# Kernel optimization log

Measured on AMD Instinct MI355X. Metric: run time of the kernel, lower is better.

Reference implementation:

```python
"""Two-layer bidirectional hybrid encoder trunk (Griffin-style parallel gated branches).

Each layer: h = RMSNorm(x); one combined input projection of h is split among
  A) differential attention (8 heads, QK-norm, partial rotary, non-causal),
  B) Conformer convolution module (GLU -> centred depthwise conv w=31 -> LayerNorm -> swish),
  C) FNet Fourier mixing (real part of 2-D DFT over (positions, group channels), 4 groups).
Each branch is projected to D_MODEL, branches are merged with per-channel sigmoid gates
computed from h, then one output projection; residual add. Then pre-RMSNorm SwiGLU FFN.

Input x: (BATCH, SEQ, D_MODEL) float32. Output: (BATCH, SEQ, D_MODEL).
"""
import math
import jax, jax.numpy as jnp
from jax import lax

D_MODEL = 1024
BATCH = 2
SEQ = 8192
DEPTH = 2

N_HEADS_A = 8
D_COMP_A = 32
D_V_A = 2 * D_COMP_A
WIDTH_A = N_HEADS_A * D_V_A
ROPE_DIMS = D_COMP_A // 4
ROPE_THETA = 500000.0
Q_BLOCK = 128
WIDTH_B = 512
CONV_WIDTH = 31
N_GROUPS_C = 4
GROUP_C = 128
WIDTH_C = N_GROUPS_C * GROUP_C
N_BRANCH = 3
IN_WIDTH = 3 * WIDTH_A + 2 * WIDTH_B + WIDTH_C
D_FF = -(-8 * D_MODEL // (3 * 256)) * 256
EPS = 1e-6


def rmsnorm(x, g):
    xf = x.astype(jnp.float32)
    y = xf * lax.rsqrt(jnp.mean(xf * xf, axis=-1, keepdims=True) + EPS)
    return (y * g.astype(jnp.float32)).astype(x.dtype)


def layernorm(x, g, b):
    xf = x.astype(jnp.float32)
    mu = jnp.mean(xf, axis=-1, keepdims=True)
    var = jnp.mean(jnp.square(xf - mu), axis=-1, keepdims=True)
    y = (xf - mu) * lax.rsqrt(var + EPS)
    return (y * g.astype(jnp.float32) + b.astype(jnp.float32)).astype(x.dtype)


def rope_tables(seq):
    pos = jnp.arange(seq, dtype=jnp.float32)
    inv = 1.0 / (ROPE_THETA ** (jnp.arange(0, ROPE_DIMS, 2, dtype=jnp.float32) / ROPE_DIMS))
    ang = pos[:, None] * inv[None, :]
    return jnp.cos(ang), jnp.sin(ang)


def apply_partial_rope(t, cos, sin):
    half = ROPE_DIMS // 2
    c = cos[None, :, None, None, :].astype(t.dtype)
    s = sin[None, :, None, None, :].astype(t.dtype)
    r1 = t[..., :half]
    r2 = t[..., half:ROPE_DIMS]
    rest = t[..., ROPE_DIMS:]
    return jnp.concatenate([r1 * c - r2 * s, r2 * c + r1 * s, rest], axis=-1)


def diff_attention(q, k, v, lam):
    b, s = q.shape[0], q.shape[1]
    nb = s // Q_BLOCK
    qb = q.reshape(b, nb, Q_BLOCK, N_HEADS_A, 2, D_COMP_A).transpose(1, 0, 2, 3, 4, 5)
    vf = v.astype(jnp.float32)
    scale = D_COMP_A ** -0.5

    def block(qi):
        sc = jnp.einsum('bqhcd,bkhcd->bhcqk', qi, k,
                        preferred_element_type=jnp.float32) * scale
        p = jax.nn.softmax(sc, axis=-1)
        w = p[:, :, 0] - lam * p[:, :, 1]
        return jnp.einsum('bhqk,bkhe->bqhe', w, vf)

    out = lax.map(block, qb)
    return out.transpose(1, 0, 2, 3, 4).reshape(b, s, N_HEADS_A, D_V_A).astype(v.dtype)


def setup_inputs(seed: int = 0) -> dict:
    key = jax.random.key(seed)
    ks = jax.random.split(key, 24)
    f32 = jnp.float32
    L, D = DEPTH, D_MODEL

    def nrm(k, shape, scale):
        return jax.random.normal(k, shape, f32) * scale

    return {
        'x': nrm(ks[0], (BATCH, SEQ, D), 1.0),
        'norm1_g': 1.0 + nrm(ks[1], (L, D), 0.02),
        'w_in': nrm(ks[2], (L, D, IN_WIDTH), D ** -0.5),
        'qnorm_g': 1.0 + nrm(ks[3], (L, D_COMP_A), 0.02),
        'knorm_g': 1.0 + nrm(ks[4], (L, D_COMP_A), 0.02),
        'lambda_q1': nrm(ks[5], (L, D_COMP_A), 0.1),
        'lambda_k1': nrm(ks[6], (L, D_COMP_A), 0.1),
        'lambda_q2': nrm(ks[7], (L, D_COMP_A), 0.1),
        'lambda_k2': nrm(ks[8], (L, D_COMP_A), 0.1),
        'subln_g': 1.0 + nrm(ks[9], (L, D_V_A), 0.02),
        'w_proj_a': nrm(ks[10], (L, WIDTH_A, D), WIDTH_A ** -0.5),
        'conv_w': nrm(ks[11], (L, CONV_WIDTH, WIDTH_B), CONV_WIDTH ** -0.5),
        'conv_b': nrm(ks[12], (L, WIDTH_B), 0.02),
        'conv_ln_g': 1.0 + nrm(ks[13], (L, WIDTH_B), 0.02),
        'conv_ln_b': nrm(ks[14], (L, WIDTH_B), 0.02),
        'w_proj_b': nrm(ks[15], (L, WIDTH_B, D), WIDTH_B ** -0.5),
        'w_proj_c': nrm(ks[16], (L, WIDTH_C, D), WIDTH_C ** -0.5),
        'w_gate': nrm(ks[17], (L, D, N_BRANCH * D), D ** -0.5),
        'b_gate': nrm(ks[18], (L, N_BRANCH * D), 0.02),
        'w_out': nrm(ks[19], (L, D, D), D ** -0.5),
        'norm2_g': 1.0 + nrm(ks[20], (L, D), 0.02),
        'w_ffn_in': nrm(ks[21], (L, D, 2 * D_FF), D ** -0.5),
        'w_ffn_out': nrm(ks[22], (L, D_FF, D), D_FF ** -0.5),
    }


def reference(x, norm1_g, w_in, qnorm_g, knorm_g, lambda_q1, lambda_k1, lambda_q2, lambda_k2,
              subln_g, w_proj_a, conv_w, conv_b, conv_ln_g, conv_ln_b, w_proj_b, w_proj_c,
              w_gate, b_gate, w_out, norm2_g, w_ffn_in, w_ffn_out):
    b, s, d = x.shape
    cos, sin = rope_tables(s)
    for l in range(DEPTH):
        h = rmsnorm(x, norm1_g[l])
        u = h @ w_in[l]
        o = 0
        q = u[..., o:o + WIDTH_A].reshape(b, s, N_HEADS_A, 2, D_COMP_A); o += WIDTH_A
        k = u[..., o:o + WIDTH_A].reshape(b, s, N_HEADS_A, 2, D_COMP_A); o += WIDTH_A
        v = u[..., o:o + WIDTH_A].reshape(b, s, N_HEADS_A, D_V_A); o += WIDTH_A
        glu_in = u[..., o:o + 2 * WIDTH_B]; o += 2 * WIDTH_B
        four_in = u[..., o:o + WIDTH_C]

        q = apply_partial_rope(rmsnorm(q, qnorm_g[l]), cos, sin)
        k = apply_partial_rope(rmsnorm(k, knorm_g[l]), cos, sin)
        lam_init = 0.8 - 0.6 * math.exp(-0.3 * l)
        lam = (jnp.exp(jnp.sum(lambda_q1[l].astype(jnp.float32) * lambda_k1[l].astype(jnp.float32)))
               - jnp.exp(jnp.sum(lambda_q2[l].astype(jnp.float32) * lambda_k2[l].astype(jnp.float32)))
               + lam_init)
        att = diff_attention(q, k, v, lam)
        att = rmsnorm(att, subln_g[l]) * (1.0 - lam_init)
        y_a = att.reshape(b, s, WIDTH_A) @ w_proj_a[l]

        ga, gb = jnp.split(glu_in, 2, axis=-1)
        g = ga * jax.nn.sigmoid(gb)
        cv = lax.conv_general_dilated(
            g, conv_w[l].reshape(CONV_WIDTH, 1, WIDTH_B), window_strides=(1,),
            padding=[((CONV_WIDTH - 1) // 2, (CONV_WIDTH - 1) // 2)],
            dimension_numbers=('NWC', 'WIO', 'NWC'), feature_group_count=WIDTH_B)
        cv = layernorm(cv + conv_b[l], conv_ln_g[l], conv_ln_b[l])
        y_b = jax.nn.silu(cv) @ w_proj_b[l]

        fc = four_in.astype(jnp.float32).reshape(b, s, N_GROUPS_C, GROUP_C)
        fr = jnp.fft.fft2(fc, axes=(1, 3), norm='ortho').real.astype(x.dtype)
        y_c = fr.reshape(b, s, WIDTH_C) @ w_proj_c[l]

        gates = jax.nn.sigmoid(h @ w_gate[l] + b_gate[l]).reshape(b, s, N_BRANCH, d)
        merged = gates[:, :, 0] * y_a + gates[:, :, 1] * y_b + gates[:, :, 2] * y_c
        x = x + merged @ w_out[l]

        h2 = rmsnorm(x, norm2_g[l])
        f_gate, f_up = jnp.split(h2 @ w_ffn_in[l], 2, axis=-1)
        x = x + (jax.nn.silu(f_gate) * f_up) @ w_ffn_out[l]
    return x
```

## Files before the change

kernel.hip:

```cpp
#include <hip/hip_runtime.h>
#include <hip/hip_cooperative_groups.h>
#include <cstdio>
#include <cstdint>
namespace cg = cooperative_groups;

#ifndef PHMASK
#define PHMASK 0xFFFF
#endif
#define PHON(b) ((PHMASK >> (b)) & 1)
#ifndef FAST_GEMM
#define FAST_GEMM 1
#endif
#ifndef FAST_ATTN
#define FAST_ATTN 1
#endif
#ifndef MK_ONE_LAUNCH
#define MK_ONE_LAUNCH 1
#endif

#define LAS __attribute__((address_space(3)))
typedef unsigned short bf16_t;
typedef short bf16x8 __attribute__((ext_vector_type(8)));
typedef float f32x4 __attribute__((ext_vector_type(4)));
typedef float f32x2 __attribute__((ext_vector_type(2)));
typedef unsigned u32x4 __attribute__((ext_vector_type(4)));
typedef unsigned u32x2 __attribute__((ext_vector_type(2)));
typedef __bf16 bf16x2_t __attribute__((ext_vector_type(2)));

constexpr int BATCH = 2, SEQ = 8192, DM = 1024, M = BATCH * SEQ, DEPTH = 2;
constexpr int NH = 8, DFF = 2816, CONVW = 31;
constexpr int NIN = 3072, NGATE = 3072, KMRG = 1536, NF1 = 2 * DFF;
constexpr int UP = 2560;
constexpr int AP = 1536;
constexpr float EPS = 1e-6f;
constexpr float QSCALE = 0.17677669529663687f * 1.4426950408889634f;
constexpr int NTHREADS = 512, NWAVES = 8;
constexpr int LDS_BYTES = 147456;
constexpr int NPHASE = 8;

constexpr size_t MiB = 1u << 20;
constexpr size_t WS_ROPE = 0;
constexpr size_t WS_TW = 256 * 1024;
constexpr size_t WS_BAR = 512 * 1024;
constexpr size_t WS_SSQA = 1 * MiB;
constexpr size_t WS_SSQB = 2 * MiB;
constexpr size_t WS_WIN = 4 * MiB;
constexpr size_t WS_WG = 10 * MiB;
constexpr size_t WS_WM = 16 * MiB;
constexpr size_t WS_WO = 19 * MiB;
constexpr size_t WS_WF1 = 21 * MiB;
constexpr size_t WS_WF2 = 32 * MiB;
constexpr size_t WS_WF2B = 248 * MiB;
constexpr size_t WS_XB = 40 * MiB;
constexpr size_t WS_ABUF = 72 * MiB;
constexpr size_t WS_U = 120 * MiB;
constexpr size_t WS_MRG = WS_U;
constexpr size_t WS_GATE = 200 * MiB;
constexpr size_t WS_END = 254 * MiB;

__device__ __forceinline__ unsigned pk2(float lo, float hi) { f32x2 v = {lo, hi}; bf16x2_t b = __builtin_convertvector(v, bf16x2_t); return __builtin_bit_cast(unsigned, b); }
__device__ __forceinline__ float bflo(unsigned u) { return __uint_as_float(u << 16); }
__device__ __forceinline__ float bfhi(unsigned u) { return __uint_as_float(u & 0xffff0000u); }
__device__ __forceinline__ float bf1(bf16_t h) { return __uint_as_float((unsigned)h << 16); }
__device__ __forceinline__ bf16_t f2bf(float f) { return (bf16_t)(pk2(f, 0.f) & 0xffffu); }
__device__ __forceinline__ void store8(bf16_t* p, f32x4 a, f32x4 b) { u32x4 w; w.x = pk2(a[0], a[1]); w.y = pk2(a[2], a[3]); w.z = pk2(b[0], b[1]); w.w = pk2(b[2], b[3]); *(__attribute__((address_space(1))) u32x4*)p = w; }
__device__ __forceinline__ void load8(const bf16_t* p, f32x4& a, f32x4& b) { const u32x4 w = *(const __attribute__((address_space(1))) u32x4*)p; a = (f32x4){bflo(w.x), bfhi(w.x), bflo(w.y), bfhi(w.y)}; b = (f32x4){bflo(w.z), bfhi(w.z), bflo(w.w), bfhi(w.w)}; }
__device__ __forceinline__ float sigmoidf_(float x) { return __builtin_amdgcn_rcpf(1.f + __builtin_amdgcn_exp2f(-1.4426950408889634f * x)); }
__device__ __forceinline__ float row_rstd(const float* ssq, int r) {
    const f32x4* p = (const f32x4*)(ssq + (size_t)r * 16); const f32x4 a = p[0], b = p[1], c = p[2], d = p[3];
    const float s = ((a[0] + a[1]) + (a[2] + a[3])) + ((b[0] + b[1]) + (b[2] + b[3])) + ((c[0] + c[1]) + (c[2] + c[3])) + ((d[0] + d[1]) + (d[2] + d[3]));
    return __builtin_amdgcn_rsqf(s * (1.f / 1024.f) + EPS);
}
__device__ __forceinline__ float wave_sum(float v) {
#pragma unroll
    for (int o = 1; o < 64; o <<= 1) v += __shfl_xor(v, o);
    return v;
}
#define LDS_WAIT() asm volatile("s_waitcnt lgkmcnt(0)" ::: "memory")
__device__ __forceinline__ int my_tid(int w) {
    int l; asm volatile("v_mbcnt_lo_u32_b32 %0, -1, 0\n\tv_mbcnt_hi_u32_b32 %0, -1, %0" : "=v"(l) : "s"(w));
    return w * 64 + l;
}

constexpr int BM = 256, NXCD = 8, WGM = 2;
#define P1_WGM 4
struct Unit { int pm, pn, half; };
struct Gemm { const bf16_t* A; const bf16_t* Bt; int M, N, K; };
__device__ __forceinline__ int perm32(int rho) { const int n = rho >> 4, i = rho & 15; return 8 * (i >> 2) + 4 * n + (i & 3); }
template <int WGM_, int ROT_ = 0> struct StaticOrderT {
    static constexpr bool HALVES = false;
    int nM, nN, nwg, G, c;
    __device__ __forceinline__ void init(int M_, int N_, int G_, int c_) { nM = M_ / BM; nN = N_ / BM; nwg = nM * nN; G = G_; c = c_; }
    __device__ __forceinline__ void map(int wgid, Unit& u) const {
        { const int q = nwg / NXCD, r = nwg % NXCD, xcd = wgid % NXCD, off = wgid / NXCD; wgid = (xcd < r ? xcd * (q + 1) : r * (q + 1) + (xcd - r) * q) + off; }
        const int nig = WGM_ * nN, gid = wgid / nig, fm = gid * WGM_, gsz = (nM - fm) < WGM_ ? (nM - fm) : WGM_;
        u.pm = fm + ((wgid % nig) % gsz); u.pn = (wgid % nig) / gsz; if constexpr (ROT_ != 0) { u.pn += ROT_ * (gid & 1); if (u.pn >= nN) u.pn -= nN; }
    }
    __device__ __forceinline__ bool next(int i, Unit& u) const {
        const long L = (long)i * G + c; if (L >= nwg) return false;
        u.half = 0;
        int wgid = (int)L; { const int q = nwg / NXCD, r = nwg % NXCD, xcd = wgid % NXCD, off = wgid / NXCD; wgid = (xcd < r ? xcd * (q + 1) : r * (q + 1) + (xcd - r) * q) + off; }
        const int nig = WGM_ * nN, gid = wgid / nig, fm = gid * WGM_, gsz = (nM - fm) < WGM_ ? (nM - fm) : WGM_;
        u.pm = fm + ((wgid % nig) % gsz); u.pn = (wgid % nig) / gsz; if constexpr (ROT_ != 0) { u.pn += ROT_ * (gid & 1); if (u.pn >= nN) u.pn -= nN; } return true;
    }
};
using StaticOrder = StaticOrderT<WGM>;

struct TailHalfOrder : StaticOrder {
    static constexpr bool HALVES = true;
    __device__ __forceinline__ bool next(int i, Unit& u) const {
        const int rem = nwg % G, full = nwg / G;
        const bool tail = (2 * rem == G) && (i == full);
        const int L = tail ? full * G + (c % rem) : i * G + c;
        if (L >= nwg) return false;
        int pm_, pn_;
        { int wgid = L; const int q = nwg / NXCD, r = nwg % NXCD, xcd = wgid % NXCD, off = wgid / NXCD; wgid = (xcd < r ? xcd * (q + 1) : r * (q + 1) + (xcd - r) * q) + off;
          const int nig = WGM * nN, gid = wgid / nig, fm = gid * WGM, gsz = (nM - fm) < WGM ? (nM - fm) : WGM; pm_ = fm + ((wgid % nig) % gsz); pn_ = (wgid % nig) / gsz; }
        u.pm = pm_; u.pn = pn_; u.half = tail ? 1 + c / rem : 0; return true;
    }
};

#define FOR_AI_M _Pragma("unroll") for (int ai = 0; ai < 2; ++ai) _Pragma("unroll") for (int m = 0; m < 4; ++m)

template <class Epi>
__device__ __forceinline__ void gemm_phase_simple(LAS unsigned char* lds, const Gemm g, const StaticOrder& S, const Epi& E, int wv) {
    int tid = my_tid(wv);
    const int wid = __builtin_amdgcn_readfirstlane(tid >> 6), lane = tid & 63, wr = wid >> 2, wc = wid & 3, fr = lane & 15, fq = lane >> 4;
    const int K = g.K;
    Unit u;
    for (int i = 0; S.next(i, u); ++i) {
        f32x4 acc[2][2][4][2];
#pragma unroll
        for (int a = 0; a < 2; ++a)
#pragma unroll
            for (int b = 0; b < 2; ++b)
#pragma unroll
                for (int m = 0; m < 4; ++m)
#pragma unroll
                    for (int n = 0; n < 2; ++n) acc[a][b][m][n] = (f32x4){0.f, 0.f, 0.f, 0.f};
        const bf16_t* Ab = g.A + (size_t)(u.pm * BM + wr * 64 + fr) * K + fq * 8;
        const bf16_t* Bb = g.Bt + (size_t)(u.pn * BM + wc * 32) * K + fq * 8;
        const int p0 = perm32(fr), p1 = perm32(16 + fr);
        for (int k0 = 0; k0 < K; k0 += 32) {
            if constexpr (Epi::MID_K > 0) { if (k0 > 0 && (k0 % Epi::MID_K) == 0) E.mid(acc, u, k0 / Epi::MID_K - 1, wr, wc, fr, fq); }
            bf16x8 a[2][4], b[2][2];
#pragma unroll
            for (int ai = 0; ai < 2; ++ai)
#pragma unroll
                for (int m = 0; m < 4; ++m) a[ai][m] = *(const bf16x8*)(Ab + (size_t)(ai * 128 + m * 16) * K + k0);
#pragma unroll
            for (int bj = 0; bj < 2; ++bj) { b[bj][0] = *(const bf16x8*)(Bb + (size_t)(bj * 128 + p0) * K + k0); b[bj][1] = *(const bf16x8*)(Bb + (size_t)(bj * 128 + p1) * K + k0); }
#pragma unroll
            for (int ai = 0; ai < 2; ++ai)
#pragma unroll
                for (int bj = 0; bj < 2; ++bj)
#pragma unroll
                    for (int m = 0; m < 4; ++m)
#pragma unroll
                        for (int n = 0; n < 2; ++n) acc[ai][bj][m][n] = __builtin_amdgcn_mfma_f32_16x16x32_bf16(b[bj][n], a[ai][m], acc[ai][bj][m][n], 0, 0, 0);
        }
        LAS float* rtab = (LAS float*)(lds + 131072);
        if constexpr (Epi::NEED_RSTD) { __syncthreads(); if (tid < 256) rtab[tid] = row_rstd(E.ssq, u.pm * BM + tid); __syncthreads(); }
        E(acc, u, wr, wc, fr, fq, rtab);
    }
}

constexpr int BK = 64, HALF = 128, HTB = HALF * BK * 2, STAGE_BYTES = 8 * HTB;
__host__ __device__ __forceinline__ int lds_byte(int r, int c) { const int st = (r >> 4) * 2 + (c >> 5), rr = r & 15, cc = c & 31, ob = rr * 64 + cc * 2; return st * 1024 + (ob ^ (((ob >> 9) & 1) << 5)); }
__host__ __device__ __forceinline__ void stage_rc(int b, int& R, int& C) { const int st = b / 1024, sb = b % 1024, swz = sb ^ (((sb >> 9) & 1) << 5); R = (st >> 1) * 16 + swz / 64; C = (st & 1) * 32 + (swz % 64) / 2; }
template <class Epi, class Sched, bool ALIGN_EPI = false, bool SP2 = false>
__device__ __forceinline__ void gemm_phase(LAS unsigned char* lds, const Gemm g, const Sched& S, const Epi& E, int wv) {
    int tid = my_tid(wv);
    const int wid = __builtin_amdgcn_readfirstlane(tid >> 6), lane = tid & 63, wr = wid >> 2, wc = wid & 3, fr = lane & 15, fq = lane >> 4;
    const int K = g.K, nt = K / BK;
    unsigned voffA[2], voffB[2];
#pragma unroll
    for (int i = 0; i < 2; ++i) { int R, C; stage_rc(tid * 16 + i * 8192, R, C); const int Rb = (R & ~31) + perm32(R & 31);
        voffA[i] = (unsigned)(R * K + C) * 2u; voffB[i] = (unsigned)(Rb * K + C) * 2u; }
    const size_t kstep = (size_t)(BK * 2);
    const size_t hstep = (size_t)HALF * K * 2;
    const size_t tstep = 2 * hstep;
    const unsigned ldsw = (unsigned)wid * 1024u;
    const int aoff = lds_byte(wr * 64 + fr, fq * 8), boff = lds_byte(wc * 32 + fr, fq * 8);
#define PG8_SA(b, h) (((b) * 2 + (h)) * HTB)
#define PG8_SB(b, h) ((4 + (b) * 2 + (h)) * HTB)
#define PG8_STAGE(bufoff, gbase, voff) do { _Pragma("unroll") for (int _i = 0; _i < 2; ++_i) \
        __builtin_amdgcn_global_load_lds((const unsigned*)((const char*)(gbase) + (voff)[_i]), (LAS unsigned*)(lds + (bufoff) + ldsw + _i * 8192), 16, 0, 0); } while (0)
#define PG8_LDA(dst, b, h) do { _Pragma("unroll") for (int m = 0; m < 4; ++m) _Pragma("unroll") for (int k = 0; k < 2; ++k) dst[m][k] = *(const LAS bf16x8*)(lds + PG8_SA(b, h) + aoff + m * 2048 + k * 1024); } while (0)
#define PG8_LDB(dst, b, h) do { _Pragma("unroll") for (int n = 0; n < 2; ++n) _Pragma("unroll") for (int k = 0; k < 2; ++k) dst[n][k] = *(const LAS bf16x8*)(lds + PG8_SB(b, h) + boff + n * 2048 + k * 1024); } while (0)
#define PG8_MMA(ai, bj, At, Bt) do { __builtin_amdgcn_s_setprio(1); _Pragma("unroll") for (int m = 0; m < 4; ++m) _Pragma("unroll") for (int n = 0; n < 2; ++n) _Pragma("unroll") for (int k = 0; k < 2; ++k) \
        acc[ai][bj][m][n] = __builtin_amdgcn_mfma_f32_16x16x32_bf16(Bt[n][k], At[m][k], acc[ai][bj][m][n], 0, 0, 0); __builtin_amdgcn_s_setprio(0); } while (0)
#define PG8_WAIT_V(n) asm volatile("s_waitcnt vmcnt(" #n ")" ::: "memory")
#define PG8_WAIT_L(n) asm volatile("s_waitcnt lgkmcnt(" #n ")" ::: "memory")
#define PG8_BAR __builtin_amdgcn_s_barrier()
#define PG8_SCHED __builtin_amdgcn_sched_barrier(0)
    Unit cur, nxt; int ui = 0;
    if (!S.next(0, cur)) return;
    f32x4 acc[2][2][4][2];
#pragma unroll
    for (int a = 0; a < 2; ++a)
#pragma unroll
        for (int b = 0; b < 2; ++b)
#pragma unroll
            for (int m = 0; m < 4; ++m)
#pragma unroll
                for (int n = 0; n < 2; ++n) acc[a][b][m][n] = (f32x4){0.f, 0.f, 0.f, 0.f};
    bf16x8 At[4][2], B0[2][2], B1[2][2];
    const char* cA = (const char*)g.A + (size_t)cur.pm * tstep; const char* cB = (const char*)g.Bt + (size_t)cur.pn * tstep;
    if constexpr (SP2) {
        PG8_STAGE(PG8_SB(0, 0), cB, voffB); PG8_STAGE(PG8_SB(0, 1), cB + hstep, voffB); PG8_STAGE(PG8_SA(0, 0), cA, voffA); PG8_STAGE(PG8_SA(0, 1), cA + hstep, voffA);
        if (wr == 1) PG8_BAR;
        PG8_WAIT_V(2); PG8_BAR;
        PG8_STAGE(PG8_SB(1, 0), cB + kstep, voffB); PG8_STAGE(PG8_SA(1, 0), cA + kstep, voffA); PG8_STAGE(PG8_SB(1, 1), cB + hstep + kstep, voffB);
        PG8_WAIT_V(6); PG8_BAR;
    } else {
        PG8_STAGE(PG8_SB(0, 0), cB, voffB); PG8_STAGE(PG8_SA(0, 0), cA, voffA); PG8_STAGE(PG8_SB(0, 1), cB + hstep, voffB); PG8_STAGE(PG8_SA(0, 1), cA + hstep, voffA);
        if (wr == 1) PG8_BAR;
        PG8_WAIT_V(4); PG8_BAR;
        PG8_STAGE(PG8_SB(1, 0), cB + kstep, voffB); PG8_STAGE(PG8_SA(1, 0), cA + kstep, voffA); PG8_STAGE(PG8_SB(1, 1), cB + hstep + kstep, voffB);
        PG8_WAIT_V(6); PG8_BAR;
    }
    for (;;) {
        const bool has_next = S.next(ui + 1, nxt);
        const char* nA = has_next ? (const char*)g.A + (size_t)nxt.pm * tstep : cA; const char* nB = has_next ? (const char*)g.Bt + (size_t)nxt.pn * tstep : cB;
        for (int t = 0; t < nt; t += 2) {
            const bool last = (t == nt - 2);
            const char* a1 = cA + (size_t)(t + 1) * kstep;
            const char* a2 = last ? nA : cA + (size_t)(t + 2) * kstep; const char* b2 = last ? nB : cB + (size_t)(t + 2) * kstep;
            const char* a3 = a2 + kstep; const char* b3 = b2 + kstep;
            if constexpr (Epi::MID_K > 0) { if (t > 0 && (t * BK) % Epi::MID_K == 0) E.mid(acc, cur, (t * BK) / Epi::MID_K - 1, wr, wc, fr, fq); }
            if constexpr (SP2) {
            PG8_LDB(B0, 0, 0); PG8_LDB(B1, 0, 1); PG8_SCHED; PG8_LDA(At, 0, 0); PG8_STAGE(PG8_SA(1, 1), a1 + hstep, voffA);
            PG8_WAIT_V(8); PG8_WAIT_L(0); PG8_BAR; if (!Sched::HALVES || cur.half != 2) { PG8_MMA(0, 0, At, B0); PG8_MMA(0, 1, At, B1); } PG8_BAR; PG8_SCHED;
            PG8_LDA(At, 0, 1); PG8_STAGE(PG8_SB(0, 0), b2, voffB); PG8_STAGE(PG8_SB(0, 1), b2 + hstep, voffB); PG8_STAGE(PG8_SA(0, 0), a2, voffA);
            PG8_WAIT_V(8); PG8_WAIT_L(0); PG8_BAR; if (!Sched::HALVES || cur.half != 1) { PG8_MMA(1, 0, At, B0); PG8_MMA(1, 1, At, B1); } PG8_BAR; PG8_SCHED;
            PG8_LDB(B0, 1, 0); PG8_LDB(B1, 1, 1); PG8_SCHED; PG8_LDA(At, 1, 0); PG8_STAGE(PG8_SA(0, 1), a2 + hstep, voffA);
            PG8_WAIT_V(8); PG8_WAIT_L(0); PG8_BAR; if (!Sched::HALVES || cur.half != 2) { PG8_MMA(0, 0, At, B0); PG8_MMA(0, 1, At, B1); } PG8_BAR; PG8_SCHED;
            PG8_LDA(At, 1, 1); PG8_STAGE(PG8_SB(1, 0), b3, voffB); PG8_STAGE(PG8_SB(1, 1), b3 + hstep, voffB); PG8_STAGE(PG8_SA(1, 0), a3, voffA);
            PG8_WAIT_V(8); PG8_WAIT_L(0); PG8_BAR; if (!Sched::HALVES || cur.half != 1) { PG8_MMA(1, 0, At, B0); PG8_MMA(1, 1, At, B1); } PG8_BAR; PG8_SCHED;
            } else {
            PG8_LDB(B0, 0, 0); PG8_SCHED; PG8_LDA(At, 0, 0); PG8_STAGE(PG8_SA(1, 1), a1 + hstep, voffA);
            PG8_WAIT_L(8); PG8_BAR; PG8_WAIT_L(0); PG8_MMA(0, 0, At, B0); PG8_BAR; PG8_SCHED;
            PG8_LDB(B1, 0, 1); PG8_STAGE(PG8_SB(0, 0), b2, voffB);
            PG8_BAR; PG8_WAIT_L(0); PG8_MMA(0, 1, At, B1); PG8_BAR;
            PG8_LDA(At, 0, 1); PG8_STAGE(PG8_SA(0, 0), a2, voffA);
            PG8_BAR; PG8_WAIT_L(0); PG8_MMA(1, 0, At, B0); PG8_BAR; PG8_SCHED;
            PG8_STAGE(PG8_SB(0, 1), b2 + hstep, voffB);
            PG8_WAIT_V(6); PG8_BAR; PG8_MMA(1, 1, At, B1); PG8_BAR;
            PG8_LDB(B0, 1, 0); PG8_SCHED; PG8_LDA(At, 1, 0); PG8_STAGE(PG8_SA(0, 1), a2 + hstep, voffA);
            PG8_WAIT_L(8); PG8_BAR; PG8_WAIT_L(0); PG8_MMA(0, 0, At, B0); PG8_BAR; PG8_SCHED;
            PG8_LDB(B1, 1, 1); PG8_STAGE(PG8_SB(1, 0), b3, voffB);
            PG8_BAR; PG8_WAIT_L(0); PG8_MMA(0, 1, At, B1); PG8_BAR;
            PG8_LDA(At, 1, 1); PG8_STAGE(PG8_SA(1, 0), a3, voffA);
            PG8_BAR; PG8_WAIT_L(0); PG8_MMA(1, 0, At, B0); PG8_BAR; PG8_SCHED;
            PG8_STAGE(PG8_SB(1, 1), b3 + hstep, voffB);
            PG8_WAIT_V(6); PG8_BAR; PG8_MMA(1, 1, At, B1); PG8_BAR;
            }
        }
        if constexpr (ALIGN_EPI) { if (wr == 0) PG8_BAR; }
        LAS float* rtab = (LAS float*)(lds + STAGE_BYTES);
        if constexpr (Epi::NEED_RSTD) { if (tid < 256) rtab[tid] = row_rstd(E.ssq, cur.pm * BM + tid); asm volatile("s_waitcnt lgkmcnt(0)" ::: "memory"); PG8_BAR; asm volatile("" ::: "memory"); }
        E(acc, cur, wr, wc, fr, fq, rtab);
        if (!has_next) break;
#pragma unroll
        for (int a = 0; a < 2; ++a)
#pragma unroll
            for (int b = 0; b < 2; ++b)
#pragma unroll
                for (int m = 0; m < 4; ++m)
#pragma unroll
                    for (int n = 0; n < 2; ++n) acc[a][b][m][n] = (f32x4){0.f, 0.f, 0.f, 0.f};
        cur = nxt; cA = nA; cB = nB; ++ui;
        if constexpr (ALIGN_EPI) { if (wr == 1) PG8_BAR; }
    }
    PG8_WAIT_V(0);
    if constexpr (!ALIGN_EPI) { if (wr == 0) PG8_BAR; }
    PG8_BAR;
#undef PG8_SA
#undef PG8_SB
#undef PG8_STAGE
#undef PG8_LDA
#undef PG8_LDB
#undef PG8_MMA
#undef PG8_WAIT_V
#undef PG8_WAIT_L
#undef PG8_BAR
#undef PG8_SCHED
}

struct EpiIn {
    static constexpr int MID_K = 0; static constexpr bool NEED_RSTD = true;
    bf16_t* U; const float* ssq; const float* gq; const float* gk; const f32x2* rope;
    __device__ __forceinline__ void operator()(f32x4 (&acc)[2][2][4][2], const Unit& u, int wr, int wc, int fr, int fq, LAS const float* rtab) const {
        const int pn = u.pn;
        if (pn < 4) {
            typedef __attribute__((address_space(1))) f32x4 gf32x4;
            const float* gg = pn < 2 ? gq : gk; const float qs = pn < 2 ? QSCALE : 1.f;
            const f32x4 g0 = *(const gf32x4*)(gg + 8 * fq) * qs, g1 = *(const gf32x4*)(gg + 8 * fq + 4) * qs;
#pragma unroll
            for (int ai = 0; ai < 2; ++ai) {
                f32x4 cs[4][2];
#pragma unroll
                for (int m = 0; m < 4; ++m) { const int pos = (u.pm * BM + ai * 128 + wr * 64 + m * 16 + fr) & (SEQ - 1);
                    cs[m][0] = *(const gf32x4*)(rope + pos * 4); cs[m][1] = *(const gf32x4*)(rope + pos * 4 + 2); }
#pragma unroll
                for (int m = 0; m < 4; ++m) {
                    const int r = u.pm * BM + ai * 128 + wr * 64 + m * 16 + fr;
                    const float rs = rtab[ai * 128 + wr * 64 + m * 16 + fr];
                    bf16_t* urow = U + (size_t)r * UP;
#pragma unroll
                    for (int bj = 0; bj < 2; ++bj) {
                        f32x4 v0 = acc[ai][bj][m][0] * rs, v1 = acc[ai][bj][m][1] * rs;
                        float ss = (v0[0] * v0[0] + v0[1] * v0[1]) + (v0[2] * v0[2] + v0[3] * v0[3]) + (v1[0] * v1[0] + v1[1] * v1[1]) + (v1[2] * v1[2] + v1[3] * v1[3]);
                        ss += __shfl_xor(ss, 16); ss += __shfl_xor(ss, 32);
                        const float inv = __builtin_amdgcn_rsqf(ss * (1.f / 32.f) + EPS);
                        v0 = v0 * inv * g0; v1 = v1 * inv * g1;
                        if (fq == 0) {
#pragma unroll
                            for (int i = 0; i < 4; ++i) { const float c_ = cs[m][i >> 1][(i & 1) * 2], s_ = cs[m][i >> 1][(i & 1) * 2 + 1]; const float a = v0[i], b = v1[i]; v0[i] = a * c_ - b * s_; v1[i] = b * c_ + a * s_; }
                        }
                        store8(urow + pn * 256 + bj * 128 + wc * 32 + 8 * fq, v0, v1);
                    }
                }
            }
            return;
        }
        FOR_AI_M {
            const int r = u.pm * BM + ai * 128 + wr * 64 + m * 16 + fr;
            const float rs = rtab[ai * 128 + wr * 64 + m * 16 + fr];
            bf16_t* urow = U + (size_t)r * UP;
            if (pn < 6) {
#pragma unroll
                for (int bj = 0; bj < 2; ++bj) store8(urow + pn * 256 + bj * 128 + wc * 32 + 8 * fq, acc[ai][bj][m][0] * rs, acc[ai][bj][m][1] * rs);
            } else if (pn < 10) {
                f32x4 o[2];
                const float irs = __builtin_amdgcn_rcpf(rs);
#pragma unroll
                for (int n = 0; n < 2; ++n) { const f32x4 gb = acc[ai][1][m][n] * (rs * -1.4426950408889634f);
#pragma unroll
                    for (int j = 0; j < 4; ++j) o[n][j] = acc[ai][0][m][n][j] * __builtin_amdgcn_rcpf(__builtin_fmaf(__builtin_amdgcn_exp2f(gb[j]), irs, irs)); }
                store8(urow + 1536 + (pn - 6) * 128 + wc * 32 + 8 * fq, o[0], o[1]);
            } else {
#pragma unroll
                for (int bj = 0; bj < 2; ++bj) store8(urow + 2048 + (pn - 10) * 256 + bj * 128 + wc * 32 + 8 * fq, acc[ai][bj][m][0] * rs, acc[ai][bj][m][1] * rs);
            }
        }
    }
};
__device__ __forceinline__ size_t gates_off(int pm, int pn12, int wr, int wc, int e, int fr, int fq) { return ((((size_t)(pm * 12 + pn12) * 8 + (wr * 4 + wc)) * 16 + e) * 64 + (fq * 16 + fr)) * 8; }
typedef unsigned u32x2_t __attribute__((ext_vector_type(2)));
struct EpiGate {
    static constexpr int MID_K = 0; static constexpr bool NEED_RSTD = true;
    unsigned char* Gt; const float* ssq; const float* bias;
    __device__ __forceinline__ void operator()(f32x4 (&acc)[2][2][4][2], const Unit& u, int wr, int wc, int fr, int fq, LAS const float* rtab) const {
        const int c0 = u.pn * BM + wc * 32 + 8 * fq;
        typedef __attribute__((address_space(1))) f32x4 gf32x4;
        f32x4 bvn[2][2];
#pragma unroll
        for (int bj = 0; bj < 2; ++bj)
#pragma unroll
            for (int n = 0; n < 2; ++n) bvn[bj][n] = *(const gf32x4*)(bias + c0 + bj * 128 + 4 * n) * -1.4426950408889634f;
        FOR_AI_M {
            const int r = u.pm * BM + ai * 128 + wr * 64 + m * 16 + fr;
            const float rsn = rtab[ai * 128 + wr * 64 + m * 16 + fr] * -1.4426950408889634f;
#pragma unroll
            for (int bj = 0; bj < 2; ++bj) { u32x2_t w = {0u, 0u};
#pragma unroll
                for (int n = 0; n < 2; ++n) { const f32x4 bv = bvn[bj][n];
#pragma unroll
                    for (int j = 0; j < 4; ++j) {
                        const float e = __builtin_amdgcn_exp2f(acc[ai][bj][m][n][j] * rsn + bv[j]);
                        const float q = fmaxf(__builtin_amdgcn_rcpf(e * (1.f / 255.f) + (1.f / 255.f)), 1.f);
                        w[n] = __builtin_amdgcn_cvt_pk_u8_f32(q, j, w[n]); } }
                *(__attribute__((address_space(1))) u32x2_t*)(Gt + gates_off(u.pm, u.pn, wr, wc, ai * 8 + m * 2 + bj, fr, fq)) = w; }
        }
    }
};
struct EpiInGate {
    static constexpr int MID_K = 0; static constexpr bool NEED_RSTD = true;
    EpiIn a; EpiGate g; const float* ssq;
    __device__ __forceinline__ void operator()(f32x4 (&acc)[2][2][4][2], const Unit& u, int wr, int wc, int fr, int fq, LAS const float* rtab) const {
        if (u.pn < 12) a(acc, u, wr, wc, fr, fq, rtab);
        else { Unit v = u; v.pn = u.pn - 12; g(acc, v, wr, wc, fr, fq, rtab); }
    }
};
__device__ __forceinline__ void loadq8(const unsigned char* p, f32x4& a, f32x4& b) { const u32x2_t w = *(const u32x2_t*)p;
    a = (f32x4){(float)(w.x & 0xffu), (float)((w.x >> 8) & 0xffu), (float)((w.x >> 16) & 0xffu), (float)(w.x >> 24)};
    b = (f32x4){(float)(w.y & 0xffu), (float)((w.y >> 8) & 0xffu), (float)((w.y >> 16) & 0xffu), (float)(w.y >> 24)}; }
struct EpiMerge {
    static constexpr int MID_K = 512; static constexpr bool NEED_RSTD = false; const float* ssq;
    const unsigned char* Gt; bf16_t* Mg;
    __device__ __forceinline__ void mid(f32x4 (&acc)[2][2][4][2], const Unit& u, int seg, int wr, int wc, int fr, int fq) const {
        typedef __attribute__((address_space(1))) u32x2_t gu32x2;
#pragma unroll
        for (int ai = 0; ai < 2; ++ai) {
            u32x2_t qa[4][2], qb[4][2];
#pragma unroll
            for (int m = 0; m < 4; ++m)
#pragma unroll
                for (int bj = 0; bj < 2; ++bj) { const int e = ai * 8 + m * 2 + bj;
                    qa[m][bj] = *(const gu32x2*)(Gt + gates_off(u.pm, seg * 4 + u.pn, wr, wc, e, fr, fq)); qb[m][bj] = *(const gu32x2*)(Gt + gates_off(u.pm, (seg + 1) * 4 + u.pn, wr, wc, e, fr, fq)); }
#pragma unroll
            for (int m = 0; m < 4; ++m)
#pragma unroll
                for (int bj = 0; bj < 2; ++bj) { const u32x2_t wa = qa[m][bj], wb = qb[m][bj];
                    const f32x4 a0 = (f32x4){(float)(wa.x & 0xffu), (float)((wa.x >> 8) & 0xffu), (float)((wa.x >> 16) & 0xffu), (float)(wa.x >> 24)}, a1 = (f32x4){(float)(wa.y & 0xffu), (float)((wa.y >> 8) & 0xffu), (float)((wa.y >> 16) & 0xffu), (float)(wa.y >> 24)};
                    const f32x4 b0 = (f32x4){(float)(wb.x & 0xffu), (float)((wb.x >> 8) & 0xffu), (float)((wb.x >> 16) & 0xffu), (float)(wb.x >> 24)}, b1 = (f32x4){(float)(wb.y & 0xffu), (float)((wb.y >> 8) & 0xffu), (float)((wb.y >> 16) & 0xffu), (float)(wb.y >> 24)};
#pragma unroll
                    for (int j = 0; j < 4; ++j) { acc[ai][bj][m][0][j] *= a0[j] * __builtin_amdgcn_rcpf(b0[j]); acc[ai][bj][m][1][j] *= a1[j] * __builtin_amdgcn_rcpf(b1[j]); } }
        }
    }
    __device__ __forceinline__ void operator()(f32x4 (&acc)[2][2][4][2], const Unit& u, int wr, int wc, int fr, int fq, LAS const float* rtab) const {
        const int c0 = u.pn * BM + wc * 32 + 8 * fq;
        typedef __attribute__((address_space(1))) u32x2_t gu32x2;
#pragma unroll
        for (int ai = 0; ai < 2; ++ai) {
            u32x2_t gq[4][2];
#pragma unroll
            for (int m = 0; m < 4; ++m)
#pragma unroll
                for (int bj = 0; bj < 2; ++bj) gq[m][bj] = *(const gu32x2*)(Gt + gates_off(u.pm, 8 + u.pn, wr, wc, ai * 8 + m * 2 + bj, fr, fq));
#pragma unroll
            for (int m = 0; m < 4; ++m) {
                const int r = u.pm * BM + ai * 128 + wr * 64 + m * 16 + fr;
#pragma unroll
                for (int bj = 0; bj < 2; ++bj) { const u32x2_t w = gq[m][bj];
                    const f32x4 a0 = (f32x4){(float)(w.x & 0xffu), (float)((w.x >> 8) & 0xffu), (float)((w.x >> 16) & 0xffu), (float)(w.x >> 24)};
                    const f32x4 a1 = (f32x4){(float)(w.y & 0xffu), (float)((w.y >> 8) & 0xffu), (float)((w.y >> 16) & 0xffu), (float)(w.y >> 24)};
                    store8(Mg + (size_t)r * DM + c0 + bj * 128, acc[ai][bj][m][0] * (a0 * (1.f / 255.f)), acc[ai][bj][m][1] * (a1 * (1.f / 255.f))); }
            }
        }
    }
};
template <bool FINAL>
struct EpiRes {
    static constexpr int MID_K = 0; static constexpr bool NEED_RSTD = false;
    float* out; bf16_t* xb; float* ssq;
    __device__ __forceinline__ void operator()(f32x4 (&acc)[2][2][4][2], const Unit& u, int wr, int wc, int fr, int fq, LAS const float* rtab) const {
        typedef __attribute__((address_space(1))) u32x4 gu32x4;
        const int c0 = u.pn * BM + wc * 32 + 8 * fq;
#pragma unroll
        for (int ai = 0; ai < 2; ++ai) {
            u32x4 xr[4][2];
#pragma unroll
            for (int m = 0; m < 4; ++m)
#pragma unroll
                for (int bj = 0; bj < 2; ++bj) xr[m][bj] = *(const gu32x4*)(xb + (size_t)(u.pm * BM + ai * 128 + wr * 64 + m * 16 + fr) * DM + c0 + bj * 128);
#pragma unroll
            for (int m = 0; m < 4; ++m) {
                const int r = u.pm * BM + ai * 128 + wr * 64 + m * 16 + fr;
                float ss = 0.f;
#pragma unroll
                for (int bj = 0; bj < 2; ++bj) {
                    const size_t off = (size_t)r * DM + c0 + bj * 128;
                    const u32x4 w = xr[m][bj];
                    const f32x4 b0 = (f32x4){bflo(w.x), bfhi(w.x), bflo(w.y), bfhi(w.y)}, b1 = (f32x4){bflo(w.z), bfhi(w.z), bflo(w.w), bfhi(w.w)};
                    const f32x4 x0 = b0 + acc[ai][bj][m][0], x1 = b1 + acc[ai][bj][m][1];
                    if constexpr (FINAL) { *(f32x4*)(out + off) = x0; *(f32x4*)(out + off + 4) = x1; }
                    else store8(xb + off, x0, x1);
                    ss += (x0[0] * x0[0] + x0[1] * x0[1]) + (x0[2] * x0[2] + x0[3] * x0[3]) + (x1[0] * x1[0] + x1[1] * x1[1]) + (x1[2] * x1[2] + x1[3] * x1[3]);
                }
                ss += __shfl_xor(ss, 16); ss += __shfl_xor(ss, 32);
                if (!FINAL && fq == 0) ssq[(size_t)r * 16 + u.pn * 4 + wc] = ss;
            }
        }
    }
};
struct EpiFfnIn {
    static constexpr int MID_K = 0; static constexpr bool NEED_RSTD = true;
    bf16_t* HF; const float* ssq;
    __device__ __forceinline__ void operator()(f32x4 (&acc)[2][2][4][2], const Unit& u, int wr, int wc, int fr, int fq, LAS const float* rtab) const {
        FOR_AI_M {
            if (u.half && ai != u.half - 1) continue;
            const int r = u.pm * BM + ai * 128 + wr * 64 + m * 16 + fr;
            const float rs = rtab[ai * 128 + wr * 64 + m * 16 + fr];
            f32x4 o[2];
            const float irs2 = __builtin_amdgcn_rcpf(rs * rs);
#pragma unroll
            for (int n = 0; n < 2; ++n) { const f32x4 gt = acc[ai][0][m][n] * (rs * -1.4426950408889634f), gu = acc[ai][0][m][n] * acc[ai][1][m][n];
#pragma unroll
                for (int j = 0; j < 4; ++j) o[n][j] = gu[j] * __builtin_amdgcn_rcpf(__builtin_fmaf(__builtin_amdgcn_exp2f(gt[j]), irs2, irs2)); }
            store8(HF + (size_t)r * DFF + u.pn * 128 + wc * 32 + 8 * fq, o[0], o[1]);
        }
    }
};

struct Args { const float* in[23]; float* out; unsigned char* ws; int ph_lo, ph_hi; };
#define INP(A, k) ({ int i_ = (k); asm volatile("" : "+s"(i_)); (A).in[i_]; })
enum { I_X = 0, I_N1G, I_WIN, I_QNG, I_KNG, I_LQ1, I_LK1, I_LQ2, I_LK2, I_SUBG, I_WPA, I_CW, I_CB, I_CLG, I_CLB, I_WPB, I_WPC, I_WGATE, I_BGATE, I_WOUT, I_N2G, I_WF1, I_WF2 };

__device__ __forceinline__ int fperm(int kx) {
    const int g = kx >> 7, kp = (kx & 127) >> 2, i = kx & 3;
    const int col = kp == 0 ? (i == 0 ? 0 : (i == 1 ? 1 : (i == 2 ? 127 : 64))) : (i == 0 ? 2 * kp : (i == 1 ? 2 * kp + 1 : (i == 2 ? 127 - 2 * kp : 128 - 2 * kp)));
    return g * 128 + col;
}
__device__ __forceinline__ void tr_item(const float* W, int ldw, int srccol, const float* rowscale, bf16_t* WT, int ldk, int koff, int k0, int n0, LAS float* scr, int lane, bool rowperm = false) {
    float tv[32];
#pragma unroll
    for (int i = 0; i < 32; ++i) { const int kk = 2 * i + (lane >> 5); const int kx = rowperm ? fperm(k0 + kk) : k0 + kk; tv[i] = __builtin_nontemporal_load(W + (size_t)kx * ldw + srccol + (lane & 31)); }
#pragma unroll
    for (int i = 0; i < 32; ++i) { const int kk = 2 * i + (lane >> 5); float v = tv[i]; if (rowscale) v *= rowscale[k0 + kk]; scr[kk * 33 + (lane & 31)] = v; }
    LDS_WAIT();
    const int c = lane & 7;
#pragma unroll
    for (int j = 0; j < 4; ++j) { const int n = (lane >> 3) + 8 * j; const LAS float* s = scr + (8 * c) * 33 + n;
        u32x4 o; o.x = pk2(s[0 * 33], s[1 * 33]); o.y = pk2(s[2 * 33], s[3 * 33]); o.z = pk2(s[4 * 33], s[5 * 33]); o.w = pk2(s[6 * 33], s[7 * 33]);
        *(u32x4*)(WT + (size_t)(n0 + n) * ldk + koff + k0 + 8 * c) = o; }
    LDS_WAIT();
}

__device__ __forceinline__ void p0_prep(const Args& A, int layer, LAS unsigned char* lds, int G, int wv) {
    int tid = my_tid(wv);
    const int lane = tid & 63, wave = __builtin_amdgcn_readfirstlane(tid >> 6);
    unsigned char* ws = A.ws;
    LAS float* scr = (LAS float*)(lds + wave * 16384);
    LAS f32x2* cs128 = (LAS f32x2*)(lds + 8 * 16384);
    if (tid < 128) { float s, c; sincospif((float)tid * (1.f / 64.f), &s, &c); cs128[tid] = (f32x2){c, s}; }
    __syncthreads();
    const int gw = blockIdx.x * NWAVES + wave, NGW = G * NWAVES;
    const float* w_in = INP(A, I_WIN) + (size_t)layer * DM * NIN; const float* n1g = INP(A, I_N1G) + layer * DM; const float* n2g = INP(A, I_N2G) + layer * DM;
    const float* w_gate = INP(A, I_WGATE) + (size_t)layer * DM * NGATE;
    const float* wpa = INP(A, I_WPA) + (size_t)layer * 512 * DM; const float* wpb = INP(A, I_WPB) + (size_t)layer * 512 * DM; const float* wpc = INP(A, I_WPC) + (size_t)layer * 512 * DM;
    const float* w_out = INP(A, I_WOUT) + (size_t)layer * DM * DM;
    const float* wf1 = INP(A, I_WF1) + (size_t)layer * DM * NF1; const float* wf2 = INP(A, I_WF2) + (size_t)layer * DFF * DM;
    bf16_t* Win_t = (bf16_t*)(ws + WS_WIN); bf16_t* Wg_t = (bf16_t*)(ws + WS_WG); bf16_t* Wm_t = (bf16_t*)(ws + WS_WM); bf16_t* Wo_t = (bf16_t*)(ws + WS_WO);
    bf16_t* Wf1_t = (bf16_t*)(ws + WS_WF1); bf16_t* Wf2_t = (bf16_t*)(ws + ((layer & 1) ? WS_WF2B : WS_WF2));
    constexpr int I_A = 16 * 80, I_B = 16 * 96, I_C = 3 * 8 * 32, I_D = 16 * 32, I_E = 16 * 176, I_F = 44 * 32, NITEMS = I_A + I_B + I_C + I_D + I_E + I_F;
    for (int it = gw; it < NITEMS; it += NGW) {
        int r = it;
        if (r < I_A) { const int kb = r / 80, nb = r % 80, n0 = nb * 32; int src = n0;
            if (n0 >= 1536) { const int t = (n0 - 1536) >> 8, w = (n0 - 1536) & 255; src = 1536 + (w >> 7) * 512 + t * 128 + (w & 127); }
            tr_item(w_in, NIN, src, n1g, Win_t, DM, 0, kb * 64, n0, scr, lane); continue; } r -= I_A;
        if (r < I_B) { const int kb = r / 96, nb = r % 96; tr_item(w_gate, NGATE, nb * 32, n1g, Wg_t, DM, 0, kb * 64, nb * 32, scr, lane); continue; } r -= I_B;
        if (r < I_C) { const int br = r / 256, q = r % 256, kb = q / 32, nb = q % 32; const float* W = br == 0 ? wpa : (br == 1 ? wpb : wpc);
            tr_item(W, DM, nb * 32, nullptr, Wm_t, KMRG, br * 512, kb * 64, nb * 32, scr, lane, br == 2); continue; } r -= I_C;
        if (r < I_D) { const int kb = r / 32, nb = r % 32; tr_item(w_out, DM, nb * 32, nullptr, Wo_t, DM, 0, kb * 64, nb * 32, scr, lane); continue; } r -= I_D;
        if (r < I_E) { const int kb = r / 176, nb = r % 176, n0 = nb * 32; const int t = n0 >> 8, w = n0 & 255; const int src = (w >> 7) * DFF + t * 128 + (w & 127);
            tr_item(wf1, NF1, src, n2g, Wf1_t, DM, 0, kb * 64, n0, scr, lane); continue; } r -= I_E;
        { const int kb = r / 32, nb = r % 32; tr_item(wf2, DM, nb * 32, nullptr, Wf2_t, DFF, 0, kb * 64, nb * 32, scr, lane); }
    }
    for (int it = gw; it < DM * 4; it += NGW) {
        const int k = __builtin_amdgcn_readfirstlane(it >> 2), g = __builtin_amdgcn_readfirstlane(it & 3);
        const float* wr_ = w_in + (size_t)k * NIN + 2560 + g * 128;
        const int j0 = lane, j1 = lane + 64, q0 = j0 >> 1, q1 = j1 >> 1; float s0 = 0.f, s1 = 0.f;
#pragma unroll 16
        for (int c = 0; c < 128; ++c) { const float wv_ = wr_[c];
            const f32x2 e0 = cs128[(q0 * c) & 127], e1 = cs128[(q1 * c) & 127];
            float t0 = (j0 & 1) ? -e0.y : e0.x; if (j0 < 2) t0 = (j0 == 0 || !(c & 1)) ? 1.f : -1.f;
            const float t1 = (j1 & 1) ? -e1.y : e1.x;
            s0 += wv_ * t0; s1 += wv_ * t1; }
        const float sc = n1g[k] * (1.f / 1024.f);
        Win_t[(size_t)(2560 + g * 128 + j0) * DM + k] = f2bf(s0 * sc); Win_t[(size_t)(2560 + g * 128 + j1) * DM + k] = f2bf(s1 * sc);
    }
    if (layer == 0) {
        const float* x = INP(A, I_X); bf16_t* XB = (bf16_t*)(ws + WS_XB); float* ssq = (float*)(ws + WS_SSQA);
        for (int m0 = gw * 2; m0 < M; m0 += NGW * 2) {
            f32x4 v[2][4];
#pragma unroll
            for (int rr = 0; rr < 2; ++rr) { const f32x4* xr = (const f32x4*)(x + (size_t)(m0 + rr) * DM) + lane;
#pragma unroll
                for (int j = 0; j < 4; ++j) v[rr][j] = xr[64 * j]; }
#pragma unroll
            for (int rr = 0; rr < 2; ++rr) { u32x2* o8 = (u32x2*)(XB + (size_t)(m0 + rr) * DM) + lane; float s = 0.f;
#pragma unroll
                for (int j = 0; j < 4; ++j) { const f32x4 w = v[rr][j]; s += (w[0] * w[0] + w[1] * w[1]) + (w[2] * w[2] + w[3] * w[3]); o8[64 * j] = (u32x2){pk2(w[0], w[1]), pk2(w[2], w[3])}; }
                s = wave_sum(s);
                if (lane < 16) ssq[(size_t)(m0 + rr) * 16 + lane] = lane == 0 ? s : 0.f; }
        }
        f32x2* rope = (f32x2*)(ws + WS_ROPE); f32x2* tw = (f32x2*)(ws + WS_TW);
        for (int o = blockIdx.x * NTHREADS + tid; o < SEQ * 4; o += G * NTHREADS) {
            const int pos = o >> 2, i = o & 3; const float inv = i == 0 ? 1.0f : (i == 1 ? 0.037606031f : (i == 2 ? 0.0014142136f : 5.3183104e-05f));
            const float ang = (float)pos * inv; double t = (double)ang * 0.15915494309189535; t -= __builtin_rint(t); float s, c; sincospif((float)(2.0 * t), &s, &c); rope[o] = (f32x2){c, s};
        }
        for (int o = blockIdx.x * NTHREADS + tid; o < SEQ; o += G * NTHREADS) { float s, c; sincospif((float)o * (1.f / 4096.f), &s, &c); tw[o] = (f32x2){c, -s}; }
    }
}

__device__ __forceinline__ void attn_unit_ref(const Args& A, int layer, int unit, LAS unsigned char* lds, int wv) {
    int tid = my_tid(wv); unsigned char* ws = A.ws;
    const bf16_t* U = (const bf16_t*)(ws + WS_U); bf16_t* AB = (bf16_t*)(ws + WS_ABUF);
    const int b = unit >> 9, h = (unit >> 6) & 7, qb = unit & 63;
    const int qrow = tid & 127, comp = (tid >> 7) & 1, dh = tid >> 8;
    const float* gq = INP(A, I_QNG) + layer * 32; const float* gk = INP(A, I_KNG) + layer * 32;
    float gqm = 0.f, gkm = 0.f;
    for (int i = 0; i < 32; ++i) { gqm = fmaxf(gqm, fabsf(gq[i])); gkm = fmaxf(gkm, fabsf(gk[i])); }
    const float bound = QSCALE * 32.f * gqm * gkm;
    float d1 = 0.f, d2 = 0.f;
    for (int i = 0; i < 32; ++i) { d1 += INP(A, I_LQ1)[layer * 32 + i] * INP(A, I_LK1)[layer * 32 + i]; d2 += INP(A, I_LQ2)[layer * 32 + i] * INP(A, I_LK2)[layer * 32 + i]; }
    const float lam_init = 0.8f - 0.6f * expf(-0.3f * (float)layer);
    const float lam = expf(d1) - expf(d2) + lam_init;
    LAS float* Kt = (LAS float*)lds;
    LAS float* Vt = Kt + 64 * 64;
    const size_t tok0 = (size_t)b * SEQ;
    float q[32];
    { const bf16_t* qp = U + (tok0 + qb * 128 + qrow) * UP + h * 64 + comp * 32;
#pragma unroll
      for (int i = 0; i < 4; ++i) { f32x4 a0, a1; load8(qp + 8 * i, a0, a1);
#pragma unroll
          for (int j = 0; j < 4; ++j) { q[8 * i + j] = a0[j]; q[8 * i + 4 + j] = a1[j]; } } }
    float o[32]; float l = 0.f;
#pragma unroll
    for (int i = 0; i < 32; ++i) o[i] = 0.f;
    for (int kt = 0; kt < SEQ / 64; ++kt) {
        __syncthreads();
        { const int row = tid >> 3, ch = tid & 7; const bf16_t* kp = U + (tok0 + kt * 64 + row) * UP + 512 + h * 64 + ch * 8; const bf16_t* vp = U + (tok0 + kt * 64 + row) * UP + 1024 + h * 64 + ch * 8;
          f32x4 a0, a1; load8(kp, a0, a1); *(LAS f32x4*)(Kt + row * 64 + ch * 8) = a0; *(LAS f32x4*)(Kt + row * 64 + ch * 8 + 4) = a1;
          load8(vp, a0, a1); *(LAS f32x4*)(Vt + row * 64 + ch * 8) = a0; *(LAS f32x4*)(Vt + row * 64 + ch * 8 + 4) = a1; }
        __syncthreads();
#pragma unroll 1
        for (int kk = 0; kk < 64; ++kk) {
            const LAS float* kr = Kt + kk * 64 + comp * 32; float s = 0.f;
#pragma unroll
            for (int d = 0; d < 32; d += 4) { const f32x4 kv = *(const LAS f32x4*)(kr + d); s += q[d] * kv[0] + q[d + 1] * kv[1] + q[d + 2] * kv[2] + q[d + 3] * kv[3]; }
            const float e = exp2f(s - bound); l += e;
            const LAS float* vr = Vt + kk * 64 + dh * 32;
#pragma unroll
            for (int d = 0; d < 32; d += 4) { const f32x4 vv = *(const LAS f32x4*)(vr + d); o[d] += e * vv[0]; o[d + 1] += e * vv[1]; o[d + 2] += e * vv[2]; o[d + 3] += e * vv[3]; }
        }
    }
    __syncthreads();
    LAS float* X = (LAS float*)lds;
    const float il = 1.f / l;
    if (comp == 0) {
#pragma unroll
        for (int d = 0; d < 32; ++d) X[qrow * 65 + dh * 32 + d] = o[d] * il;
    }
    __syncthreads();
    if (comp == 1) {
#pragma unroll
        for (int d = 0; d < 32; ++d) X[qrow * 65 + dh * 32 + d] -= lam * o[d] * il;
    }
    __syncthreads();
    if (tid < 128) {
        const float* sg = INP(A, I_SUBG) + layer * 64; float ss = 0.f;
#pragma unroll 8
        for (int d = 0; d < 64; ++d) { const float v = X[tid * 65 + d]; ss += v * v; }
        const float inv = (1.f - lam_init) / sqrtf(ss * (1.f / 64.f) + EPS);
        bf16_t* op = AB + (tok0 + qb * 128 + tid) * AP + h * 64;
#pragma unroll 2
        for (int i = 0; i < 8; ++i) { f32x4 a0, a1;
#pragma unroll
            for (int j = 0; j < 4; ++j) { a0[j] = X[tid * 65 + 8 * i + j] * inv * sg[8 * i + j]; a1[j] = X[tid * 65 + 8 * i + 4 + j] * inv * sg[8 * i + 4 + j]; }
            store8(op + 8 * i, a0, a1); }
    }
    __syncthreads();
}

typedef float f32x16 __attribute__((ext_vector_type(16)));
typedef short s16x4 __attribute__((ext_vector_type(4)));
typedef short v4i16_t __attribute__((ext_vector_type(4)));
constexpr int AK_ROWB = 144, AK_BYTES = 64 * AK_ROWB, AV_BYTES = 8192;
constexpr int ARING = 5;
constexpr int ALDS_K = 0, ALDS_V = ARING * AK_BYTES, ALDS_WS = ALDS_V + ARING * AV_BYTES, ALDS_STG = 0, ASTG_ROW = 68, ASTG_BYTES = 32 * ASTG_ROW * 4, ALDS_END = ALDS_WS + NWAVES * 256;
static_assert(NWAVES * ASTG_BYTES <= ALDS_WS, "attention output stage overlays the K/V rings only");
static_assert(ALDS_END <= LDS_BYTES, "attention LDS map");
__device__ __forceinline__ int crow(int r, int hi) { return (r & 3) + 8 * (r >> 2) + 4 * hi; }
__device__ __forceinline__ s16x4 vtr(LAS const unsigned char* p) { return __builtin_bit_cast(s16x4, __builtin_amdgcn_ds_read_tr16_b64_v4i16((LAS v4i16_t*)p)); }

#define SBAR() __builtin_amdgcn_sched_barrier(0)
__device__ __forceinline__ bf16x8 kfrag(LAS const unsigned char* kb, int Gq) {
    return *(LAS const bf16x8*)(kb + (Gq < 4 ? 1 : 0) * 32 * AK_ROWB + (4 * (Gq & 1) + 2 * ((Gq >> 1) & 1)) * 16); }
template <int G>
__device__ __forceinline__ void attn_hgroup(f32x16 (&o)[2][2], f32x16 (&S)[2][2], u32x4 (&PW)[2][4], s16x4 (&vl)[4], s16x4 (&vh)[4], bf16x8 (&kf)[4], const bf16x8 (&qr)[2][2],
                                            LAS const unsigned char* vb, LAS const unsigned char* vbn, LAS const unsigned char* kbA, LAS const unsigned char* kbB,
                                            f32x4& la, f32x4& lb, const bf16x8& sel, const f32x16& zero16) {
    constexpr int c = G & 1, ks = G >> 1, hf = ks >> 1, s_ = ks & 1, PB = G < 4 ? 2 : 0;
    if constexpr (c == 0) { constexpr int kn = (ks + 1) & 3; LAS const unsigned char* vp = ks == 3 ? vbn : vb;
#pragma unroll
        for (int d0 = 0; d0 < 2; ++d0) { vl[(kn & 1) * 2 + d0] = vtr(vp + d0 * 4096 + kn * 1024); vh[(kn & 1) * 2 + d0] = vtr(vp + d0 * 4096 + kn * 1024 + 512); } }
    kf[(G + 2) & 3] = kfrag(G < 2 ? kbA : kbB, (G + 2) & 7);
    const bf16x8 pa = __builtin_bit_cast(bf16x8, PW[c][ks]);
    const s16x4 v0l = vl[(ks & 1) * 2], v0h = vh[(ks & 1) * 2], v1l = vl[(ks & 1) * 2 + 1], v1h = vh[(ks & 1) * 2 + 1];
    const bf16x8 vf0 = (bf16x8){v0l[0], v0l[1], v0l[2], v0l[3], v0h[0], v0h[1], v0h[2], v0h[3]}, vf1 = (bf16x8){v1l[0], v1l[1], v1l[2], v1l[3], v1h[0], v1h[1], v1h[2], v1h[3]};
    float e[8];
    __builtin_amdgcn_s_setprio(PB + 1); SBAR(); o[c][0] = __builtin_amdgcn_mfma_f32_32x32x16_bf16(pa, vf0, o[c][0], 0, 0, 0);
#pragma unroll
    for (int j = 0; j < 3; ++j) e[j] = __builtin_amdgcn_exp2f(S[c][hf][8 * s_ + j]);
    asm volatile("" : "+v"(e[0]), "+v"(e[1]), "+v"(e[2]));
    SBAR();
    o[c][1] = __builtin_amdgcn_mfma_f32_32x32x16_bf16(pa, vf1, o[c][1], 0, 0, 0);
#pragma unroll
    for (int j = 3; j < 6; ++j) e[j] = __builtin_amdgcn_exp2f(S[c][hf][8 * s_ + j]);
    asm volatile("" : "+v"(e[3]), "+v"(e[4]), "+v"(e[5]));
    SBAR();
    if constexpr (c == 0) { la = __builtin_amdgcn_mfma_f32_16x16x32_bf16(pa, sel, la, 0, 0, 0); asm volatile("" : "+v"(la)); }
    else { lb = __builtin_amdgcn_mfma_f32_16x16x32_bf16(pa, sel, lb, 0, 0, 0); asm volatile("" : "+v"(lb)); }
    e[6] = __builtin_amdgcn_exp2f(S[c][hf][8 * s_ + 6]);
    asm volatile("" : "+v"(e[6]));
    SBAR();
    { constexpr int qc = G & 1, qk = (G >> 1) & 1, qh = G < 4 ? 1 : 0;
      if constexpr (qk == 0) S[qc][qh] = __builtin_amdgcn_mfma_f32_32x32x16_bf16(kf[G & 3], qr[qc][0], zero16, 0, 0, 0);
      else S[qc][qh] = __builtin_amdgcn_mfma_f32_32x32x16_bf16(kf[G & 3], qr[qc][1], S[qc][qh], 0, 0, 0);
      __builtin_amdgcn_s_setprio(PB); }
    e[7] = __builtin_amdgcn_exp2f(S[c][hf][8 * s_ + 7]);
    PW[c][ks] = (u32x4){pk2(e[0], e[1]), pk2(e[2], e[3]), pk2(e[4], e[5]), pk2(e[6], e[7])};
    asm volatile("" : "+v"(PW[c][ks]));
    SBAR();
}

__device__ __forceinline__ void attn_unit_fast(const Args& A, int layer, int unit, LAS unsigned char* lds, float bound, float lam, float lam_init, int wv) {
    int tid = my_tid(wv); unsigned char* ws = A.ws;
    const int lane = tid & 63, r32 = lane & 31, hi = lane >> 5, wid = __builtin_amdgcn_readfirstlane(tid >> 6);
    const bf16_t* U = (const bf16_t*)(ws + WS_U); bf16_t* AB = (bf16_t*)(ws + WS_ABUF);
    const int b = unit >> 8, h = (unit >> 5) & 7, qb = unit & 31;
    const size_t tok0 = (size_t)b * SEQ; const int q0 = qb * 256 + wid * 32;
    const int srow = tid >> 3, sch = tid & 7;
    const bf16_t* kg = U + (tok0 + srow) * UP + 512 + h * 64 + sch * 8;
    const bf16_t* vg = U + (tok0 + srow) * UP + 1024 + h * 64 + sch * 8;
        const unsigned char* kgb = (const unsigned char*)(U + tok0 * UP + 512 + h * 64);
    const unsigned gvo = (unsigned)(srow * UP + sch * 8) * 2u;
    const __amdgpu_buffer_rsrc_t kvrs = __builtin_amdgcn_make_buffer_rsrc((void*)kgb, 0, 0x7fffffff, 0x00020000);
#define KTILE(j) __builtin_amdgcn_raw_buffer_load_b128(kvrs, (int)gvo, (int)((j) * (64 * UP * 2)), 0)
#define VTILE(j) __builtin_amdgcn_raw_buffer_load_b128(kvrs, (int)gvo + 1024, (int)((j) * (64 * UP * 2)), 0)
    const int kwo = srow * AK_ROWB + sch * 16, vwo = (sch >> 2) * 4096 + (srow >> 4) * 1024 + (srow & 15) * 64 + (sch & 3) * 16;
    const int kro = r32 * AK_ROWB + hi * 16;
    const int vro = ((lane >> 4) & 1) * 32 + (lane & 3) * 8 + (4 * hi + ((lane & 15) >> 2)) * 64;
    bf16x8 qr[2][2];
    { const bf16_t* qp = U + (tok0 + q0 + r32) * UP + h * 64 + hi * 8;
#pragma unroll
      for (int c = 0; c < 2; ++c)
#pragma unroll
          for (int ks = 0; ks < 2; ++ks) qr[c][ks] = *(const bf16x8*)(qp + c * 32 + ks * 16); }
    const f32x16 zero16 = {0.f, 0.f, 0.f, 0.f, 0.f, 0.f, 0.f, 0.f, 0.f, 0.f, 0.f, 0.f, 0.f, 0.f, 0.f, 0.f};
    f32x16 o[2][2];
#pragma unroll
    for (int c = 0; c < 2; ++c)
#pragma unroll
        for (int d0 = 0; d0 < 2; ++d0) o[c][d0] = zero16;
    const short selv = (((lane >> 4) ^ lane) & 1) ? (short)0 : (short)0x3F80;
    const bf16x8 sel = (bf16x8){selv, selv, selv, selv, selv, selv, selv, selv};
    f32x4 l0 = {0.f, 0.f, 0.f, 0.f}, l1 = {0.f, 0.f, 0.f, 0.f};
    constexpr int NT = SEQ / 64;
    f32x16 S[2][2]; u32x4 PW[2][4]; bf16x8 kf[4]; s16x4 vl[4], vh[4];
    __syncthreads();
    typedef __attribute__((address_space(1))) u32x4 gu32x4_;
    u32x4 kst, vst;
    const u32x4 k0_ = *(const gu32x4_*)kg, k1_ = *(const gu32x4_*)(kg + (size_t)1 * 64 * UP), v0_ = *(const gu32x4_*)vg;
    const u32x4 k2_ = *(const gu32x4_*)(kg + (size_t)2 * 64 * UP), k3_ = *(const gu32x4_*)(kg + (size_t)3 * 64 * UP), v1_ = *(const gu32x4_*)(vg + (size_t)1 * 64 * UP), v2_ = *(const gu32x4_*)(vg + (size_t)2 * 64 * UP);
    kst = *(const gu32x4_*)(kg + (size_t)4 * 64 * UP); vst = *(const gu32x4_*)(vg + (size_t)3 * 64 * UP);
    *(LAS u32x4*)(lds + ALDS_K + kwo) = k0_; *(LAS u32x4*)(lds + ALDS_K + AK_BYTES + kwo) = k1_; *(LAS u32x4*)(lds + ALDS_V + vwo) = v0_;
    __syncthreads();
    { LAS const unsigned char* kb_ = lds + ALDS_K + kro;
      bf16x8 k8[8];
#pragma unroll
      for (int i_ = 0; i_ < 8; ++i_) k8[i_] = *(LAS const bf16x8*)(kb_ + ((i_ >> 1) & 1) * 32 * AK_ROWB + (4 * (i_ >> 2) + 2 * (i_ & 1)) * 16);
#pragma unroll
      for (int c = 0; c < 2; ++c)
#pragma unroll
          for (int hf = 0; hf < 2; ++hf) { S[c][hf] = __builtin_amdgcn_mfma_f32_32x32x16_bf16(k8[c * 4 + hf * 2], qr[c][0], zero16, 0, 0, 0);
              S[c][hf] = __builtin_amdgcn_mfma_f32_32x32x16_bf16(k8[c * 4 + hf * 2 + 1], qr[c][1], S[c][hf], 0, 0, 0); }
#pragma unroll
      for (int c = 0; c < 2; ++c)
#pragma unroll
          for (int hf = 0; hf < 2; ++hf) {
#pragma unroll
              for (int r = 0; r < 16; ++r) S[c][hf][r] = __builtin_amdgcn_exp2f(S[c][hf][r]);
#pragma unroll
              for (int s_ = 0; s_ < 2; ++s_) PW[c][hf * 2 + s_] = (u32x4){pk2(S[c][hf][8 * s_], S[c][hf][8 * s_ + 1]), pk2(S[c][hf][8 * s_ + 2], S[c][hf][8 * s_ + 3]), pk2(S[c][hf][8 * s_ + 4], S[c][hf][8 * s_ + 5]), pk2(S[c][hf][8 * s_ + 6], S[c][hf][8 * s_ + 7])};
          }
      LAS const unsigned char* kb1_ = lds + ALDS_K + AK_BYTES + kro;
#pragma unroll
      for (int c = 0; c < 2; ++c) { S[c][0] = __builtin_amdgcn_mfma_f32_32x32x16_bf16(kfrag(kb1_, 4 + c), qr[c][0], zero16, 0, 0, 0);
          S[c][0] = __builtin_amdgcn_mfma_f32_32x32x16_bf16(kfrag(kb1_, 6 + c), qr[c][1], S[c][0], 0, 0, 0); }
      kf[0] = kfrag(kb1_, 0); kf[1] = kfrag(kb1_, 1);
      LAS const unsigned char* vb0_ = lds + ALDS_V + vro;
#pragma unroll
      for (int d0 = 0; d0 < 2; ++d0) { vl[d0] = vtr(vb0_ + d0 * 4096); vh[d0] = vtr(vb0_ + d0 * 4096 + 512); }
    }
    *(LAS u32x4*)(lds + ALDS_K + 2 * AK_BYTES + kwo) = k2_; *(LAS u32x4*)(lds + ALDS_K + 3 * AK_BYTES + kwo) = k3_;
    *(LAS u32x4*)(lds + ALDS_V + AV_BYTES + vwo) = v1_; *(LAS u32x4*)(lds + ALDS_V + 2 * AV_BYTES + vwo) = v2_;
    asm volatile("s_waitcnt lgkmcnt(0)" ::: "memory"); __syncthreads();
#define A_W5(x) ((x) >= ARING ? (x) - ARING : (x))
#define A_STEP(t, BAR) do { \
        const int s1_ = A_W5(sv + 1), s2_ = A_W5(sv + 2), s3_ = A_W5(sv + 3), s4_ = A_W5(sv + 4); \
        LAS const unsigned char* vb = vbP; LAS const unsigned char* vbn = lds + ALDS_V + s1_ * AV_BYTES + vro; \
        LAS const unsigned char* kbA = kbP; LAS const unsigned char* kbB = lds + ALDS_K + s2_ * AK_BYTES + kro; \
        attn_hgroup<0>(o, S, PW, vl, vh, kf, qr, vb, vbn, kbA, kbB, l0, l1, sel, zero16); attn_hgroup<1>(o, S, PW, vl, vh, kf, qr, vb, vbn, kbA, kbB, l0, l1, sel, zero16); \
        attn_hgroup<2>(o, S, PW, vl, vh, kf, qr, vb, vbn, kbA, kbB, l0, l1, sel, zero16); attn_hgroup<3>(o, S, PW, vl, vh, kf, qr, vb, vbn, kbA, kbB, l0, l1, sel, zero16); \
        { *(LAS u32x4*)(lds + ALDS_K + s4_ * AK_BYTES + kwo) = kst; *(LAS u32x4*)(lds + ALDS_V + s3_ * AV_BYTES + vwo) = vst; \
          const int kj_ = (t) + 4 < NT ? (t) + 4 : NT - 1, vj_ = (t) + 3 < NT ? (t) + 3 : NT - 1; \
          kst = KTILE(kj_); vst = VTILE(vj_); SBAR(); } \
        attn_hgroup<4>(o, S, PW, vl, vh, kf, qr, vb, vbn, kbA, kbB, l0, l1, sel, zero16); attn_hgroup<5>(o, S, PW, vl, vh, kf, qr, vb, vbn, kbA, kbB, l0, l1, sel, zero16); \
        attn_hgroup<6>(o, S, PW, vl, vh, kf, qr, vb, vbn, kbA, kbB, l0, l1, sel, zero16); attn_hgroup<7>(o, S, PW, vl, vh, kf, qr, vb, vbn, kbA, kbB, l0, l1, sel, zero16); \
        if (BAR) { asm volatile("s_waitcnt lgkmcnt(0)" ::: "memory"); __builtin_amdgcn_s_barrier(); asm volatile("" ::: "memory"); } \
        sv = s1_; vbP = vbn; kbP = kbB; } while (0)
    int sv = 0;
    LAS const unsigned char* vbP = lds + ALDS_V + vro; LAS const unsigned char* kbP = lds + ALDS_K + AK_BYTES + kro;
#pragma unroll 1
    for (int t = 1; t < NT - 1; t += 2) { A_STEP(t, false); A_STEP(t + 1, true); }
    A_STEP(NT - 1, false);
#undef A_STEP
#undef A_W5
#undef KTILE
#undef VTILE
    typedef __attribute__((address_space(1))) f32x4 gf32x4_;
    const float* sg = INP(A, I_SUBG) + layer * 64;
    const f32x4 g0 = *(const gf32x4_*)(sg + (lane & 7) * 8), g1 = *(const gf32x4_*)(sg + (lane & 7) * 8 + 4);
    {
        LAS const unsigned char* vb_ = lds + ALDS_V + ((NT - 1) % ARING) * AV_BYTES + vro;
        s16x4 tl_[4][2], th_[4][2];
#pragma unroll
        for (int ks = 0; ks < 4; ++ks)
#pragma unroll
            for (int d0 = 0; d0 < 2; ++d0) { tl_[ks][d0] = vtr(vb_ + d0 * 4096 + ks * 1024); th_[ks][d0] = vtr(vb_ + d0 * 4096 + ks * 1024 + 512); }
#pragma unroll
        for (int ks = 0; ks < 4; ++ks)
#pragma unroll
            for (int d0 = 0; d0 < 2; ++d0) {
                const s16x4 lo_ = tl_[ks][d0], hi_ = th_[ks][d0];
                const bf16x8 vf_ = (bf16x8){lo_[0], lo_[1], lo_[2], lo_[3], hi_[0], hi_[1], hi_[2], hi_[3]};
                o[0][d0] = __builtin_amdgcn_mfma_f32_32x32x16_bf16(__builtin_bit_cast(bf16x8, PW[0][ks]), vf_, o[0][d0], 0, 0, 0);
                o[1][d0] = __builtin_amdgcn_mfma_f32_32x32x16_bf16(__builtin_bit_cast(bf16x8, PW[1][ks]), vf_, o[1][d0], 0, 0, 0); }
#pragma unroll
        for (int ks = 0; ks < 4; ++ks) {
            l0 = __builtin_amdgcn_mfma_f32_16x16x32_bf16(__builtin_bit_cast(bf16x8, PW[0][ks]), sel, l0, 0, 0, 0);
            l1 = __builtin_amdgcn_mfma_f32_16x16x32_bf16(__builtin_bit_cast(bf16x8, PW[1][ks]), sel, l1, 0, 0, 0); }
    }
    asm volatile("s_waitcnt lgkmcnt(0)" ::: "memory"); __syncthreads();
    LAS float* wsf = (LAS float*)(lds + ALDS_WS) + wid * 64;
    if ((lane & 15) < 2) {
#pragma unroll
        for (int r = 0; r < 4; ++r) { const int qr_ = 4 * (lane >> 4) + r + 16 * (lane & 15); wsf[qr_] = __builtin_amdgcn_rcpf(l0[r]); wsf[32 + qr_] = lam * __builtin_amdgcn_rcpf(l1[r]); } }
    LDS_WAIT();
    LAS float* stg = (LAS float*)(lds + ALDS_STG + wid * ASTG_BYTES);
#pragma unroll
    for (int r = 0; r < 16; ++r) { const int row = crow(r, hi); const float i0 = wsf[row], i1 = wsf[32 + row];
#pragma unroll
        for (int d0 = 0; d0 < 2; ++d0) stg[row * ASTG_ROW + d0 * 32 + r32] = o[0][d0][r] * i0 - o[1][d0][r] * i1; }
    LDS_WAIT();
    const int ch = lane & 7;
#pragma unroll
    for (int i = 0; i < 4; ++i) { const int row = i * 8 + (lane >> 3);
        const f32x4 v0 = *(LAS const f32x4*)(stg + row * ASTG_ROW + ch * 8), v1 = *(LAS const f32x4*)(stg + row * ASTG_ROW + ch * 8 + 4);
        float ss = (v0[0] * v0[0] + v0[1] * v0[1]) + (v0[2] * v0[2] + v0[3] * v0[3]) + (v1[0] * v1[0] + v1[1] * v1[1]) + (v1[2] * v1[2] + v1[3] * v1[3]);
        ss += __shfl_xor(ss, 1); ss += __shfl_xor(ss, 2); ss += __shfl_xor(ss, 4);
        const float inv = (1.f - lam_init) * __builtin_amdgcn_rsqf(ss * (1.f / 64.f) + EPS);
        store8(AB + (tok0 + q0 + row) * AP + h * 64 + ch * 8, v0 * inv * g0, v1 * inv * g1); }
    __syncthreads();
}


__device__ __forceinline__ void conv_item(const Args& A, int layer, int item, LAS unsigned char* lds, int wv) {
    int tid = my_tid(wv); const int lane = tid & 63, wave = tid >> 6; unsigned char* ws = A.ws;
    const bf16_t* U = (const bf16_t*)(ws + WS_U); bf16_t* AB = (bf16_t*)(ws + WS_ABUF);
    const int b = item >> 7, t0 = (item & 127) * 64, c = tid;
    const float* cw = INP(A, I_CW) + (size_t)layer * CONVW * 512;
    float w[CONVW], prev[CONVW], cur[CONVW], nxt[CONVW];
#pragma unroll
    for (int j = 0; j < CONVW; ++j) { w[j] = cw[j * 512 + c]; prev[j] = 0.f; }
    const float bias = INP(A, I_CB)[layer * 512 + c];
    LAS float* T = (LAS float*)lds;
    LAS f32x2* st = (LAS f32x2*)(lds + 64 * 513 * 4);
    const bf16_t* gin = U + ((size_t)b * SEQ) * UP + 1536 + c;
    __syncthreads();
#define CV_LOAD(dst, base) do { unsigned short raw_[CONVW]; \
        _Pragma("unroll") for (int p = 0; p < CONVW; ++p) { const int r = (base) + p, ti = t0 + r - 15; const int tc = ti < 0 ? 0 : (ti > SEQ - 1 ? SEQ - 1 : ti); raw_[p] = gin[(size_t)tc * UP]; } \
        _Pragma("unroll") for (int p = 0; p < CONVW; ++p) { const int r = (base) + p, ti = t0 + r - 15; dst[p] = (r < 94 && ti >= 0 && ti < SEQ) ? bf1(raw_[p]) : 0.f; } } while (0)
    CV_LOAD(prev, 0); CV_LOAD(cur, CONVW);
    { float s = bias;
#pragma unroll
      for (int j = 0; j < CONVW; ++j) s += prev[j] * w[j];
      T[0 * 513 + c] = s; }
#pragma unroll 1
    for (int base = CONVW; base < 3 * CONVW; base += CONVW) {
        CV_LOAD(nxt, base + CONVW);
#pragma unroll
        for (int p = 0; p < CONVW; ++p) {
            float s = bias;
#pragma unroll
            for (int j = 0; j < CONVW; ++j) { const int q = p - 30 + j; s += (q < 0 ? prev[q + CONVW] : cur[q]) * w[j]; }
            T[(base + p - 30) * 513 + c] = s;
        }
#pragma unroll
        for (int p = 0; p < CONVW; ++p) { prev[p] = cur[p]; cur[p] = nxt[p]; }
    }
    { float s = bias;
#pragma unroll
      for (int j = 0; j < CONVW; ++j) s += (j < 30 ? prev[j + 1] : cur[0]) * w[j];
      T[63 * 513 + c] = s; }
#undef CV_LOAD
    __syncthreads();
#pragma unroll
    for (int i = 0; i < 8; ++i) { const int t = wave * 8 + i; float s = 0.f, s2 = 0.f;
#pragma unroll
        for (int k = 0; k < 8; ++k) { const float v = T[t * 513 + lane + 64 * k]; s += v; }
        s = wave_sum(s); const float mean = s * (1.f / 512.f);
#pragma unroll
        for (int k = 0; k < 8; ++k) { const float v = T[t * 513 + lane + 64 * k] - mean; s2 += v * v; }
        s2 = wave_sum(s2);
        if (lane == 0) st[t] = (f32x2){mean, 1.0f / sqrtf(s2 * (1.f / 512.f) + EPS)}; }
    __syncthreads();
    const float lg = INP(A, I_CLG)[layer * 512 + c], lb = INP(A, I_CLB)[layer * 512 + c];
    bf16_t* op = AB + ((size_t)b * SEQ + t0) * AP + 512 + c;
#pragma unroll 8
    for (int t = 0; t < 64; ++t) { const f32x2 s = st[t]; const float y = (T[t * 513 + c] - s.x) * s.y * lg + lb; op[(size_t)t * AP] = f2bf(y * sigmoidf_(y)); }
    __syncthreads();
}

constexpr float C32[16] = {1.0f, 0.98078528040323043f, 0.92387953251128674f, 0.83146961230254524f, 0.70710678118654757f, 0.55557023301960229f, 0.38268343236508984f, 0.19509032201612833f,
                           0.0f, -0.19509032201612819f, -0.38268343236508973f, -0.55557023301960196f, -0.70710678118654746f, -0.83146961230254535f, -0.92387953251128674f, -0.98078528040323043f};
constexpr float S32[16] = {0.0f, 0.19509032201612825f, 0.38268343236508978f, 0.55557023301960218f, 0.70710678118654746f, 0.83146961230254524f, 0.92387953251128674f, 0.98078528040323043f,
                           1.0f, 0.98078528040323043f, 0.92387953251128674f, 0.83146961230254546f, 0.70710678118654757f, 0.55557023301960218f, 0.38268343236508989f, 0.19509032201612861f};
__device__ __forceinline__ f32x2 cmul(f32x2 a, f32x2 w) { return (f32x2){a.x * w.x - a.y * w.y, a.x * w.y + a.y * w.x}; }
template <int N> __device__ __forceinline__ void fft_dif(f32x2 (&v)[N]) {
#pragma unroll
    for (int len = N; len >= 2; len >>= 1) {
        const int half = len >> 1, step = 32 / len;
#pragma unroll
        for (int i = 0; i < N; i += len)
#pragma unroll
            for (int j = 0; j < half; ++j) {
                const f32x2 a = v[i + j], b = v[i + j + half]; v[i + j] = a + b; f32x2 d = a - b;
                const int ti = j * step;
                if (ti == 0) v[i + j + half] = d;
                else if (ti == 8) v[i + j + half] = (f32x2){d.y, -d.x};
                else v[i + j + half] = (f32x2){d.x * C32[ti] + d.y * S32[ti], d.y * C32[ti] - d.x * S32[ti]};
            }
    }
}
template <int BITS> __device__ __forceinline__ constexpr int brev(int x) { int r = 0; for (int i = 0; i < BITS; ++i) r |= ((x >> i) & 1) << (BITS - 1 - i); return r; }

__device__ __forceinline__ void fft_item(const Args& A, int item, LAS unsigned char* lds, int wv) {
    int tid = my_tid(wv); unsigned char* ws = A.ws;
    const bf16_t* U = (const bf16_t*)(ws + WS_U); bf16_t* AB = (bf16_t*)(ws + WS_ABUF); const f32x2* tw = (const f32x2*)(ws + WS_TW);
    const int b = item >> 7, g = (item >> 5) & 3, kp = item & 31;
    const bf16_t* zin = U + (size_t)b * SEQ * UP + 2048 + g * 128 + 4 * kp;
    LAS f32x2* L0 = (LAS f32x2*)lds; LAS f32x2* L1 = L0 + 256 * 33;
    __syncthreads();
    {
        f32x2 x0[16], x1[16];
#pragma unroll
        for (int na = 0; na < 16; ++na) { const u32x2 raw = *(const u32x2*)(zin + (size_t)(na * 512 + tid) * UP); x0[na] = (f32x2){bflo(raw.x), bfhi(raw.x)}; x1[na] = (f32x2){bflo(raw.y), bfhi(raw.y)}; }
        fft_dif<16>(x0); fft_dif<16>(x1);
        const int nb = tid >> 5, nc = tid & 31;
#pragma unroll
        for (int ka = 0; ka < 16; ++ka) { const f32x2 w = tw[(32 * nb * ka) & 8191]; const int idx = (ka * 16 + nb) * 33 + nc; L0[idx] = cmul(x0[brev<4>(ka)], w); L1[idx] = cmul(x1[brev<4>(ka)], w); }
    }
    f32x2 tw2[16];
    { const int ka = tid >> 5, nc = tid & 31;
#pragma unroll
      for (int kb = 0; kb < 16; ++kb) tw2[kb] = tw[(nc * (ka + 16 * kb)) & 8191]; }
    __syncthreads();
    {
        const int ka = tid >> 5, nc = tid & 31;
        f32x2 x0[16], x1[16];
#pragma unroll
        for (int nb = 0; nb < 16; ++nb) { const int idx = (ka * 16 + nb) * 33 + nc; x0[nb] = L0[idx]; x1[nb] = L1[idx]; }
        fft_dif<16>(x0); fft_dif<16>(x1);
#pragma unroll
        for (int kb = 0; kb < 16; ++kb) { const f32x2 w = tw2[kb]; const int idx = (ka * 16 + kb) * 33 + nc; L0[idx] = cmul(x0[brev<4>(kb)], w); L1[idx] = cmul(x1[brev<4>(kb)], w); }
    }
    __syncthreads();
    {
        LAS f32x2* L = (tid >> 8) ? L1 : L0; const int i2 = tid & 255;
        f32x2 x[32];
#pragma unroll
        for (int nc = 0; nc < 32; ++nc) x[nc] = L[i2 * 33 + nc];
        fft_dif<32>(x);
#pragma unroll
        for (int kc = 0; kc < 32; ++kc) L[i2 * 33 + kc] = x[brev<5>(kc)];
    }
    __syncthreads();
    bf16_t* orow = AB + (size_t)b * SEQ * AP + 1024 + g * 128;
#pragma unroll 4
    for (int pass = 0; pass < 16; ++pass) {
        const int kc = tid & 31, i2 = pass * 16 + (tid >> 5), ka = i2 >> 4, kb = i2 & 15;
        const int k = ka + 16 * kb + 256 * kc, km = (SEQ - k) & (SEQ - 1);
        const int im = ((km & 15) * 16 + ((km >> 4) & 15)) * 33 + (km >> 8);
        const f32x2 a0 = L0[i2 * 33 + kc], a1 = L1[i2 * 33 + kc], m0 = L0[im], m1 = L1[im];
        bf16_t* o = orow + (size_t)k * AP + 4 * kp;
        u32x2 w;
        if (kp == 0) { w.x = pk2(0.5f * (a0.x + m0.x), a1.x); w.y = pk2(m1.x, 0.5f * (a0.y + m0.y)); }
        else { w.x = pk2(a0.x, a1.x); w.y = pk2(m1.x, m0.x); }
        *(u32x2*)o = w;
    }
    __syncthreads();
}

#if FAST_GEMM
#define RUN_GEMM(g, S, E) gemm_phase<decltype(E), decltype(S), true, true>(lds, g, S, E, wv)
#define RUN_GEMM_T(g, S, E) gemm_phase<decltype(E), TailHalfOrder, true, true>(lds, g, S, E, wv)
#else
#define RUN_GEMM(g, S, E) gemm_phase_simple(lds, g, S, E, wv)
#define RUN_GEMM_T(g, S, E) gemm_phase_simple(lds, g, S, E, wv)
#endif
#define XB_TMO      128
#define XB_XCNT(j)  (256  + 64 * (j))
#define XB_XSUB(j)  (1280 + 64 * (j))
#define XB_XGEN(j)  (2304 + 64 * (j))
#define XB_TOP      3328
#define XB_TOPGEN   3392
#define XCD_BAR_WORDS 3456
#define XB_SPIN_CAP (1u << 22)
__device__ __forceinline__ unsigned xb_ld(unsigned* p)              { return __hip_atomic_load(p, __ATOMIC_RELAXED, __HIP_MEMORY_SCOPE_AGENT); }
__device__ __forceinline__ unsigned xb_add(unsigned* p, unsigned v) { return __hip_atomic_fetch_add(p, v, __ATOMIC_RELAXED, __HIP_MEMORY_SCOPE_AGENT); }
__device__ __forceinline__ unsigned xb_xcc_id() { return (unsigned)__builtin_amdgcn_s_getreg((3 << 11) | 20) & 0xFu; }
#define XB_SPIN(cond, bar) do { unsigned _sp = 0; while (cond) { __builtin_amdgcn_s_sleep(1); \
    if ((++_sp & 255u) == 0u) { if (xb_ld(&(bar)[XB_TMO])) break; if (_sp > XB_SPIN_CAP) { atomicAdd(&(bar)[XB_TMO], 1u); break; } } } } while (0)
struct XcdBarrier { unsigned* bar; unsigned x; volatile LAS unsigned* st; };
__device__ __forceinline__ XcdBarrier xcd_barrier_post(unsigned* bar, volatile LAS unsigned* st, bool leader) {
    XcdBarrier b; b.bar = bar; b.x = xb_xcc_id(); b.st = st;
    if (leader) (void)xb_add(&bar[XB_XCNT(b.x)], 1u);
    return b;
}
__device__ __forceinline__ void xcd_barrier_complete(unsigned* bar, unsigned x, int lane, volatile LAS unsigned* st) {
    const unsigned G = gridDim.x * gridDim.y * gridDim.z;
    unsigned c, sp = 0u;
    for (;;) {
        c = lane < 16 ? xb_ld(&bar[XB_XCNT(lane)]) : 0u;
        unsigned sum = c;
#pragma unroll
        for (int o = 1; o < 64; o <<= 1) sum += (unsigned)__builtin_amdgcn_ds_bpermute((lane ^ o) << 2, (int)sum);
        if (sum == G) break;
        __builtin_amdgcn_s_sleep(1);
        if ((++sp & 255u) == 0u) { if (__builtin_amdgcn_readfirstlane(xb_ld(&bar[XB_TMO]))) break; if (sp > XB_SPIN_CAP) { if (lane == 0) atomicAdd(&bar[XB_TMO], 1u); break; } }
    }
    const unsigned cnt = (unsigned)__builtin_popcountll(__ballot(c > 0u)), mine = (unsigned)__builtin_amdgcn_readlane((int)c, (int)x);
    if (lane == 0) { st[0] = mine > 0u ? mine : 1u; st[1] = cnt > 0u ? cnt : 1u; }
}
__device__ __forceinline__ void xcd_barrier(const XcdBarrier& b, int tid) {
    const bool leader = tid == 0;
    asm volatile("s_waitcnt vmcnt(0)" ::: "memory");
    __syncthreads();
    if (b.st[0] == 0u) {
        if (tid < 64) xcd_barrier_complete(b.bar, b.x, tid, b.st);
        __syncthreads();
    }
    if (leader) {
        unsigned* bar = b.bar;
        __builtin_amdgcn_s_waitcnt(0);
        const unsigned nloc = b.st[0], nx = b.st[1];
        const unsigned old = xb_add(&bar[XB_XSUB(b.x)], 1u);
        const unsigned gen = old / nloc;
        if (old + 1u == (gen + 1u) * nloc) {
            __builtin_amdgcn_fence(__ATOMIC_RELEASE, "agent");
            asm volatile("s_waitcnt vmcnt(0)" ::: "memory");
            const unsigned og = xb_add(&bar[XB_TOP], 1u);
            const unsigned tg = og / nx;
            if (og + 1u == (tg + 1u) * nx) {
#pragma unroll
                for (unsigned j = 0; j < 16; ++j) xb_add(&bar[XB_XGEN(j)], 1u);
                xb_add(&bar[XB_TOPGEN], 1u);
            } else XB_SPIN(xb_ld(&bar[XB_TOPGEN]) == tg, bar);
            __builtin_amdgcn_fence(__ATOMIC_ACQUIRE, "agent");
            asm volatile("s_waitcnt vmcnt(0)" ::: "memory");
        } else {
            XB_SPIN(xb_ld(&bar[XB_XGEN(b.x)]) == gen, bar);
            __builtin_amdgcn_fence(__ATOMIC_ACQUIRE, "agent");
            asm volatile("s_waitcnt vmcnt(0)" ::: "memory");
        }
    }
    __syncthreads();
}

__global__ void __launch_bounds__(NTHREADS, 2) fwd_kernel(Args A) {
    extern __shared__ __attribute__((aligned(16))) unsigned char lds_raw[];
    LAS unsigned char* lds = (LAS unsigned char*)lds_raw;
    cg::grid_group grid = cg::this_grid();
    const int wv = __builtin_amdgcn_readfirstlane(threadIdx.x >> 6);
    volatile LAS unsigned* bst = (volatile LAS unsigned*)(lds + LDS_BYTES - 16);
    if (threadIdx.x == 0) { bst[0] = 0u; bst[1] = 0u; }
    __syncthreads();
    const XcdBarrier xbar = xcd_barrier_post((unsigned*)(A.ws + WS_BAR), bst, threadIdx.x == 0);
    const int G = gridDim.x;
    for (int ph = A.ph_lo; ph < A.ph_hi; ++ph) {
        if (ph > A.ph_lo && ph % NPHASE != 3 && !(ph % NPHASE == 0 && MK_ONE_LAUNCH)) { if (ph < 0) grid.sync(); else xcd_barrier(xbar, my_tid(wv)); }
        unsigned char* ws = A.ws; asm volatile("" : "+s"(ws));
        int bid = blockIdx.x; asm volatile("" : "+s"(bid));
        bf16_t* XB = (bf16_t*)(ws + WS_XB); bf16_t* AB = (bf16_t*)(ws + WS_ABUF); bf16_t* UU = (bf16_t*)(ws + WS_U); bf16_t* MG = (bf16_t*)(ws + WS_MRG);
        float* ssqA = (float*)(ws + WS_SSQA); float* ssqB = (float*)(ws + WS_SSQB);
        const int layer = ph / NPHASE, p = ph % NPHASE;
        StaticOrder S;
        if (p == 0) {
            if (PHON(0)) p0_prep(A, layer, lds, G, wv);
        } else if (p == 1 && PHON(1)) {
            Gemm g{XB, (const bf16_t*)(ws + WS_WIN), M, NIN + NGATE, DM}; StaticOrderT<P1_WGM, 12> S; S.init(M, NIN + NGATE, G, bid);
            EpiInGate E{EpiIn{UU, ssqA, INP(A, I_QNG) + layer * 32, INP(A, I_KNG) + layer * 32, (const f32x2*)(ws + WS_ROPE)}, EpiGate{ws + WS_GATE, ssqA, INP(A, I_BGATE) + layer * NGATE}, ssqA};
            RUN_GEMM(g, S, E);
        } else if (p == 2) {
            const int vcu = (G % 8 == 0) ? (bid % 8) * (G / 8) + (bid / 8) : bid;
            if (PHON(8)) {
#if FAST_ATTN
                const float* gq = INP(A, I_QNG) + layer * 32; const float* gk = INP(A, I_KNG) + layer * 32;
                const int li = my_tid(wv) & 31;
                float gqm = fabsf(gq[li]), gkm = fabsf(gk[li]), d1 = INP(A, I_LQ1)[layer * 32 + li] * INP(A, I_LK1)[layer * 32 + li], d2 = INP(A, I_LQ2)[layer * 32 + li] * INP(A, I_LK2)[layer * 32 + li];
#pragma unroll
                for (int o = 1; o < 32; o <<= 1) { gqm = fmaxf(gqm, __shfl_xor(gqm, o)); gkm = fmaxf(gkm, __shfl_xor(gkm, o)); d1 += __shfl_xor(d1, o); d2 += __shfl_xor(d2, o); }
#define RFL_F(x) x = __builtin_bit_cast(float, __builtin_amdgcn_readfirstlane(__builtin_bit_cast(int, x)))
                RFL_F(gqm); RFL_F(gkm); RFL_F(d1); RFL_F(d2);
#undef RFL_F
                const float lam_init = 0.8f - 0.6f * expf(-0.3f * (float)layer), lam = expf(d1) - expf(d2) + lam_init, bound = QSCALE * 32.f * gqm * gkm;
                for (int u = vcu; u < 512; u += G) attn_unit_fast(A, layer, u, lds, bound, lam, lam_init, wv);
#else
                for (int u = blockIdx.x; u < 1024; u += G) attn_unit_ref(A, layer, u, lds, wv);
#endif
            }
            if (PHON(9)) for (int u = vcu; u < 256; u += G) conv_item(A, layer, u, lds, wv);
            if (PHON(10)) for (int u = vcu; u < 256; u += G) fft_item(A, u, lds, wv);
        } else if (p == 4 && PHON(4)) {
            Gemm g{AB, (const bf16_t*)(ws + WS_WM), M, DM, KMRG}; S.init(M, DM, G, bid);
            EpiMerge E{nullptr, ws + WS_GATE, MG};
            RUN_GEMM(g, S, E);
        } else if (p == 5 && PHON(5)) {
            Gemm g{MG, (const bf16_t*)(ws + WS_WO), M, DM, DM}; S.init(M, DM, G, bid);
            EpiRes<false> E{nullptr, XB, ssqB};
            RUN_GEMM(g, S, E);
        } else if (p == 6 && PHON(6)) {
            Gemm g{XB, (const bf16_t*)(ws + WS_WF1), M, NF1, DM}; TailHalfOrder T; T.init(M, NF1, G, bid);
            EpiFfnIn E{UU, ssqB};
            RUN_GEMM_T(g, T, E);
        } else if (p == 7 && PHON(7)) {
            Gemm g{UU, (const bf16_t*)(ws + ((layer & 1) ? WS_WF2B : WS_WF2)), M, DM, DFF}; S.init(M, DM, G, bid);
            if (layer == DEPTH - 1) { EpiRes<true> E{A.out, XB, ssqA}; RUN_GEMM(g, S, E); }
            else { EpiRes<false> E{nullptr, XB, ssqA}; RUN_GEMM(g, S, E); }
        }
    }
}

extern "C" void kernel_launch(void* const* d_in, const int* in_sizes, int n_in, void* d_out, int out_size, void* d_ws, size_t ws_size, hipStream_t stream) {
    static int grid = 0;
    if (grid == 0) {
        if (n_in != 23 || out_size != M * DM || ws_size < WS_END) { fprintf(stderr, "kernel_launch: unexpected shapes (n_in %d, out %d, ws %zu)\n", n_in, out_size, ws_size); grid = -1; return; }
        int dev = 0, cus = 0, per_cu = 0;
        (void)hipGetDevice(&dev); (void)hipDeviceGetAttribute(&cus, hipDeviceAttributeMultiprocessorCount, dev);
        (void)hipFuncSetAttribute((const void*)fwd_kernel, hipFuncAttributeMaxDynamicSharedMemorySize, LDS_BYTES);
        (void)hipOccupancyMaxActiveBlocksPerMultiprocessor(&per_cu, (const void*)fwd_kernel, NTHREADS, LDS_BYTES);
        if (per_cu < 1) { fprintf(stderr, "kernel_launch: occupancy query says %d blocks per CU\n", per_cu); per_cu = 1; }
        (void)hipGetLastError();
        grid = cus * per_cu;
    }
    if (grid < 0) return;
    (void)hipMemsetAsync((unsigned char*)d_ws + WS_BAR, 0, 16384, stream);
    Args a{};
    for (int i = 0; i < 23; ++i) a.in[i] = (const float*)d_in[i];
    a.out = (float*)d_out; a.ws = (unsigned char*)d_ws;
#if MK_ONE_LAUNCH
    a.ph_lo = 0; a.ph_hi = DEPTH * NPHASE;
    void* args[] = {&a};
    hipError_t e = hipLaunchCooperativeKernel((const void*)fwd_kernel, dim3(grid), dim3(NTHREADS), args, LDS_BYTES, stream);
    if (e != hipSuccess) fprintf(stderr, "cooperative launch failed: %s (grid %d)\n", hipGetErrorString(e), grid);
#else
    for (int ph = 0; ph < DEPTH * NPHASE; ++ph) { a.ph_lo = ph; a.ph_hi = ph + 1; hipLaunchKernelGGL(fwd_kernel, dim3(grid), dim3(NTHREADS), LDS_BYTES, stream, a); }
#endif
}
```

Before: 2.001 ms.

## Overlap weight prep with barrier waits, prefetch attention tiles, fuse conv/FFT loads

Weight transpose and DFT-fold work for the next layer is split into chunks that non-leader waves run while the leader waits at each cross-XCD barrier, so phase 0 of later layers disappears in one-launch mode. The DFT fold now uses a complex rotation recurrence instead of table lookups. Attention prefetches the next unit's Q/K/V tiles into registers, and the conv item is reworked to process channel pairs and prefetch the FFT input, which is then fused into the same loop. The barrier spin target is also changed to a per-XCD generation counter. The trade-offs are heavier register pressure, some reduced accuracy from the rotation recurrence, and new ordering assumptions about when weights are written relative to their use.

```diff
diff --git a/kernel.hip b/kernel.hip
--- a/kernel.hip
+++ b/kernel.hip
@@ -498,18 +498,54 @@
     float tv[32];
 #pragma unroll
     for (int i = 0; i < 32; ++i) { const int kk = 2 * i + (lane >> 5); const int kx = rowperm ? fperm(k0 + kk) : k0 + kk; tv[i] = __builtin_nontemporal_load(W + (size_t)kx * ldw + srccol + (lane & 31)); }
-#pragma unroll
-    for (int i = 0; i < 32; ++i) { const int kk = 2 * i + (lane >> 5); float v = tv[i]; if (rowscale) v *= rowscale[k0 + kk]; scr[kk * 33 + (lane & 31)] = v; }
+    const int c = lane & 7;
+    f32x4 rs0 = {1.f, 1.f, 1.f, 1.f}, rs1 = {1.f, 1.f, 1.f, 1.f};
+    if (rowscale) { rs0 = *(const f32x4*)(rowscale + k0 + 8 * c); rs1 = *(const f32x4*)(rowscale + k0 + 8 * c + 4); }
+#pragma unroll
+    for (int i = 0; i < 32; ++i) { const int kk = 2 * i + (lane >> 5); scr[kk * 33 + (lane & 31)] = tv[i]; }
     LDS_WAIT();
-    const int c = lane & 7;
 #pragma unroll
     for (int j = 0; j < 4; ++j) { const int n = (lane >> 3) + 8 * j; const LAS float* s = scr + (8 * c) * 33 + n;
-        u32x4 o; o.x = pk2(s[0 * 33], s[1 * 33]); o.y = pk2(s[2 * 33], s[3 * 33]); o.z = pk2(s[4 * 33], s[5 * 33]); o.w = pk2(s[6 * 33], s[7 * 33]);
+        u32x4 o; o.x = pk2(s[0 * 33] * rs0[0], s[1 * 33] * rs0[1]); o.y = pk2(s[2 * 33] * rs0[2], s[3 * 33] * rs0[3]); o.z = pk2(s[4 * 33] * rs1[0], s[5 * 33] * rs1[1]); o.w = pk2(s[6 * 33] * rs1[2], s[7 * 33] * rs1[3]);
         *(u32x4*)(WT + (size_t)(n0 + n) * ldk + koff + k0 + 8 * c) = o; }
     LDS_WAIT();
 }
 
-__device__ __forceinline__ void p0_prep(const Args& A, int layer, LAS unsigned char* lds, int G, int wv) {
+constexpr int PI_A = 16 * 80, PI_B = 16 * 96, PI_C = 3 * 8 * 32, PI_D = 16 * 32, PI_E = 16 * 176, PI_F = 44 * 32, PI_EARLY = PI_A + PI_B, PI_LATE = PI_C + PI_D + PI_E + PI_F, PI_ALL = PI_EARLY + PI_LATE;
+__device__ __forceinline__ void prep_item(const Args& A, int layer, int it, LAS float* scr, int lane) {
+    unsigned char* ws = A.ws;
+    const float* n1g = INP(A, I_N1G) + layer * DM; const float* n2g = INP(A, I_N2G) + layer * DM;
+    int r = it;
+    if (r < PI_A) { const int kb = r / 80, nb = r % 80, n0 = nb * 32; int src = n0;
+        if (n0 >= 1536) { const int t = (n0 - 1536) >> 8, w = (n0 - 1536) & 255; src = 1536 + (w >> 7) * 512 + t * 128 + (w & 127); }
+        tr_item(INP(A, I_WIN) + (size_t)layer * DM * NIN, NIN, src, n1g, (bf16_t*)(ws + WS_WIN), DM, 0, kb * 64, n0, scr, lane); return; } r -= PI_A;
+    if (r < PI_B) { const int kb = r / 96, nb = r % 96; tr_item(INP(A, I_WGATE) + (size_t)layer * DM * NGATE, NGATE, nb * 32, n1g, (bf16_t*)(ws + WS_WG), DM, 0, kb * 64, nb * 32, scr, lane); return; } r -= PI_B;
+    if (r < PI_C) { const int br = r / 256, q = r % 256, kb = q / 32, nb = q % 32; const float* W = (br == 0 ? INP(A, I_WPA) : (br == 1 ? INP(A, I_WPB) : INP(A, I_WPC))) + (size_t)layer * 512 * DM;
+        tr_item(W, DM, nb * 32, nullptr, (bf16_t*)(ws + WS_WM), KMRG, br * 512, kb * 64, nb * 32, scr, lane, br == 2); return; } r -= PI_C;
+    if (r < PI_D) { const int kb = r / 32, nb = r % 32; tr_item(INP(A, I_WOUT) + (size_t)layer * DM * DM, DM, nb * 32, nullptr, (bf16_t*)(ws + WS_WO), DM, 0, kb * 64, nb * 32, scr, lane); return; } r -= PI_D;
+    if (r < PI_E) { const int kb = r / 176, nb = r % 176, n0 = nb * 32; const int t = n0 >> 8, w = n0 & 255; const int src = (w >> 7) * DFF + t * 128 + (w & 127);
+        tr_item(INP(A, I_WF1) + (size_t)layer * DM * NF1, NF1, src, n2g, (bf16_t*)(ws + WS_WF1), DM, 0, kb * 64, n0, scr, lane); return; } r -= PI_E;
+    { const int kb = r / 32, nb = r % 32; tr_item(INP(A, I_WF2) + (size_t)layer * DFF * DM, DM, nb * 32, nullptr, (bf16_t*)(ws + ((layer & 1) ? WS_WF2B : WS_WF2)), DFF, 0, kb * 64, nb * 32, scr, lane); }
+}
+constexpr int PI_FOLD = DM * 4;
+__device__ __forceinline__ void fold_task(const Args& A, int layer, int it, LAS const f32x2* cs128, int lane) {
+    const float* w_in = INP(A, I_WIN) + (size_t)layer * DM * NIN; const float* n1g = INP(A, I_N1G) + layer * DM; bf16_t* Win_t = (bf16_t*)(A.ws + WS_WIN);
+    const int k = __builtin_amdgcn_readfirstlane(it >> 2), g = __builtin_amdgcn_readfirstlane(it & 3);
+    const float* wr_ = w_in + (size_t)k * NIN + 2560 + g * 128;
+    const int j0 = lane, j1 = lane + 64; float s0 = 0.f, s1 = 0.f;
+    const f32x2 r0 = cs128[j0 == 1 ? 64 : (j0 >> 1)], r1 = cs128[j1 >> 1];
+    const bool sn0 = (j0 & 1) && j0 != 1, sn1 = (j1 & 1);
+    float x0 = sn0 ? 0.f : 1.f, y0 = sn0 ? 1.f : 0.f, x1 = sn1 ? 0.f : 1.f, y1 = sn1 ? 1.f : 0.f;
+#pragma unroll 16
+    for (int c = 0; c < 128; ++c) { const float wv_ = wr_[c];
+        s0 += wv_ * x0; s1 += wv_ * x1;
+        const float nx0 = x0 * r0.x - y0 * r0.y, ny0 = x0 * r0.y + y0 * r0.x, nx1 = x1 * r1.x - y1 * r1.y, ny1 = x1 * r1.y + y1 * r1.x;
+        x0 = nx0; y0 = ny0; x1 = nx1; y1 = ny1; }
+    const float sc = n1g[k] * (1.f / 1024.f);
+    Win_t[(size_t)(2560 + g * 128 + j0) * DM + k] = f2bf(s0 * sc); Win_t[(size_t)(2560 + g * 128 + j1) * DM + k] = f2bf(s1 * sc);
+}
+
+__device__ __forceinline__ void p0_prep(const Args& A, int layer, LAS unsigned char* lds, int G, int wv, bool all) {
     int tid = my_tid(wv);
     const int lane = tid & 63, wave = __builtin_amdgcn_readfirstlane(tid >> 6);
     unsigned char* ws = A.ws;
@@ -518,40 +554,8 @@
     if (tid < 128) { float s, c; sincospif((float)tid * (1.f / 64.f), &s, &c); cs128[tid] = (f32x2){c, s}; }
     __syncthreads();
     const int gw = blockIdx.x * NWAVES + wave, NGW = G * NWAVES;
-    const float* w_in = INP(A, I_WIN) + (size_t)layer * DM * NIN; const float* n1g = INP(A, I_N1G) + layer * DM; const float* n2g = INP(A, I_N2G) + layer * DM;
-    const float* w_gate = INP(A, I_WGATE) + (size_t)layer * DM * NGATE;
-    const float* wpa = INP(A, I_WPA) + (size_t)layer * 512 * DM; const float* wpb = INP(A, I_WPB) + (size_t)layer * 512 * DM; const float* wpc = INP(A, I_WPC) + (size_t)layer * 512 * DM;
-    const float* w_out = INP(A, I_WOUT) + (size_t)layer * DM * DM;
-    const float* wf1 = INP(A, I_WF1) + (size_t)layer * DM * NF1; const float* wf2 = INP(A, I_WF2) + (size_t)layer * DFF * DM;
-    bf16_t* Win_t = (bf16_t*)(ws + WS_WIN); bf16_t* Wg_t = (bf16_t*)(ws + WS_WG); bf16_t* Wm_t = (bf16_t*)(ws + WS_WM); bf16_t* Wo_t = (bf16_t*)(ws + WS_WO);
-    bf16_t* Wf1_t = (bf16_t*)(ws + WS_WF1); bf16_t* Wf2_t = (bf16_t*)(ws + ((layer & 1) ? WS_WF2B : WS_WF2));
-    constexpr int I_A = 16 * 80, I_B = 16 * 96, I_C = 3 * 8 * 32, I_D = 16 * 32, I_E = 16 * 176, I_F = 44 * 32, NITEMS = I_A + I_B + I_C + I_D + I_E + I_F;
-    for (int it = gw; it < NITEMS; it += NGW) {
-        int r = it;
-        if (r < I_A) { const int kb = r / 80, nb = r % 80, n0 = nb * 32; int src = n0;
-            if (n0 >= 1536) { const int t = (n0 - 1536) >> 8, w = (n0 - 1536) & 255; src = 1536 + (w >> 7) * 512 + t * 128 + (w & 127); }
-            tr_item(w_in, NIN, src, n1g, Win_t, DM, 0, kb * 64, n0, scr, lane); continue; } r -= I_A;
-        if (r < I_B) { const int kb = r / 96, nb = r % 96; tr_item(w_gate, NGATE, nb * 32, n1g, Wg_t, DM, 0, kb * 64, nb * 32, scr, lane); continue; } r -= I_B;
-        if (r < I_C) { const int br = r / 256, q = r % 256, kb = q / 32, nb = q % 32; const float* W = br == 0 ? wpa : (br == 1 ? wpb : wpc);
-            tr_item(W, DM, nb * 32, nullptr, Wm_t, KMRG, br * 512, kb * 64, nb * 32, scr, lane, br == 2); continue; } r -= I_C;
-        if (r < I_D) { const int kb = r / 32, nb = r % 32; tr_item(w_out, DM, nb * 32, nullptr, Wo_t, DM, 0, kb * 64, nb * 32, scr, lane); continue; } r -= I_D;
-        if (r < I_E) { const int kb = r / 176, nb = r % 176, n0 = nb * 32; const int t = n0 >> 8, w = n0 & 255; const int src = (w >> 7) * DFF + t * 128 + (w & 127);
-            tr_item(wf1, NF1, src, n2g, Wf1_t, DM, 0, kb * 64, n0, scr, lane); continue; } r -= I_E;
-        { const int kb = r / 32, nb = r % 32; tr_item(wf2, DM, nb * 32, nullptr, Wf2_t, DFF, 0, kb * 64, nb * 32, scr, lane); }
-    }
-    for (int it = gw; it < DM * 4; it += NGW) {
-        const int k = __builtin_amdgcn_readfirstlane(it >> 2), g = __builtin_amdgcn_readfirstlane(it & 3);
-        const float* wr_ = w_in + (size_t)k * NIN + 2560 + g * 128;
-        const int j0 = lane, j1 = lane + 64, q0 = j0 >> 1, q1 = j1 >> 1; float s0 = 0.f, s1 = 0.f;
-#pragma unroll 16
-        for (int c = 0; c < 128; ++c) { const float wv_ = wr_[c];
-            const f32x2 e0 = cs128[(q0 * c) & 127], e1 = cs128[(q1 * c) & 127];
-            float t0 = (j0 & 1) ? -e0.y : e0.x; if (j0 < 2) t0 = (j0 == 0 || !(c & 1)) ? 1.f : -1.f;
-            const float t1 = (j1 & 1) ? -e1.y : e1.x;
-            s0 += wv_ * t0; s1 += wv_ * t1; }
-        const float sc = n1g[k] * (1.f / 1024.f);
-        Win_t[(size_t)(2560 + g * 128 + j0) * DM + k] = f2bf(s0 * sc); Win_t[(size_t)(2560 + g * 128 + j1) * DM + k] = f2bf(s1 * sc);
-    }
+    for (int it = gw; it < (all ? PI_ALL : PI_EARLY); it += NGW) prep_item(A, layer, it, scr, lane);
+    for (int it = gw; it < PI_FOLD; it += NGW) fold_task(A, layer, it, cs128, lane);
     if (layer == 0) {
         const float* x = INP(A, I_X); bf16_t* XB = (bf16_t*)(ws + WS_XB); float* ssq = (float*)(ws + WS_SSQA);
         for (int m0 = gw * 2; m0 < M; m0 += NGW * 2) {
@@ -698,7 +702,22 @@
     SBAR();
 }
 
-__device__ __forceinline__ void attn_unit_fast(const Args& A, int layer, int unit, LAS unsigned char* lds, float bound, float lam, float lam_init, int wv) {
+__device__ __forceinline__ void attn_preload(const Args& A, int un, int wv, u32x4 (&pre)[13]) {
+    typedef __attribute__((address_space(1))) u32x4 gu32x4_;
+    const int tid = my_tid(wv), lane = tid & 63, r32 = lane & 31, hi = lane >> 5, wid = __builtin_amdgcn_readfirstlane(tid >> 6), srow = tid >> 3, sch = tid & 7;
+    const bf16_t* U = (const bf16_t*)(A.ws + WS_U);
+    const int b_ = un >> 8, h_ = (un >> 5) & 7, qb_ = un & 31; const size_t tk_ = (size_t)b_ * SEQ;
+    const bf16_t* qp_ = U + (tk_ + qb_ * 256 + wid * 32 + r32) * UP + h_ * 64 + hi * 8;
+    const bf16_t* kg_ = U + (tk_ + srow) * UP + 512 + h_ * 64 + sch * 8; const bf16_t* vg_ = kg_ + 512;
+#pragma unroll
+    for (int i_ = 0; i_ < 4; ++i_) pre[i_] = *(const gu32x4_*)(qp_ + (i_ >> 1) * 32 + (i_ & 1) * 16);
+#pragma unroll
+    for (int i_ = 0; i_ < 4; ++i_) pre[4 + i_] = *(const gu32x4_*)(kg_ + (size_t)i_ * 64 * UP);
+#pragma unroll
+    for (int i_ = 0; i_ < 3; ++i_) pre[8 + i_] = *(const gu32x4_*)(vg_ + (size_t)i_ * 64 * UP);
+    pre[11] = *(const gu32x4_*)(kg_ + (size_t)4 * 64 * UP); pre[12] = *(const gu32x4_*)(vg_ + (size_t)3 * 64 * UP);
+}
+__device__ __forceinline__ void attn_unit_fast(const Args& A, int layer, int unit, int next_unit, LAS unsigned char* lds, float bound, float lam, float lam_init, int wv, u32x4 (&pre)[13]) {
     int tid = my_tid(wv); unsigned char* ws = A.ws;
     const int lane = tid & 63, r32 = lane & 31, hi = lane >> 5, wid = __builtin_amdgcn_readfirstlane(tid >> 6);
     const bf16_t* U = (const bf16_t*)(ws + WS_U); bf16_t* AB = (bf16_t*)(ws + WS_ABUF);
@@ -716,11 +735,10 @@
     const int kro = r32 * AK_ROWB + hi * 16;
     const int vro = ((lane >> 4) & 1) * 32 + (lane & 3) * 8 + (4 * hi + ((lane & 15) >> 2)) * 64;
     bf16x8 qr[2][2];
-    { const bf16_t* qp = U + (tok0 + q0 + r32) * UP + h * 64 + hi * 8;
-#pragma unroll
-      for (int c = 0; c < 2; ++c)
-#pragma unroll
-          for (int ks = 0; ks < 2; ++ks) qr[c][ks] = *(const bf16x8*)(qp + c * 32 + ks * 16); }
+#pragma unroll
+    for (int c = 0; c < 2; ++c)
+#pragma unroll
+        for (int ks = 0; ks < 2; ++ks) qr[c][ks] = __builtin_bit_cast(bf16x8, pre[c * 2 + ks]);
     const f32x16 zero16 = {0.f, 0.f, 0.f, 0.f, 0.f, 0.f, 0.f, 0.f, 0.f, 0.f, 0.f, 0.f, 0.f, 0.f, 0.f, 0.f};
     f32x16 o[2][2];
 #pragma unroll
@@ -733,12 +751,12 @@
     constexpr int NT = SEQ / 64;
     f32x16 S[2][2]; u32x4 PW[2][4]; bf16x8 kf[4]; s16x4 vl[4], vh[4];
     __syncthreads();
-    typedef __attribute__((address_space(1))) u32x4 gu32x4_;
     u32x4 kst, vst;
-    const u32x4 k0_ = *(const gu32x4_*)kg, k1_ = *(const gu32x4_*)(kg + (size_t)1 * 64 * UP), v0_ = *(const gu32x4_*)vg;
-    const u32x4 k2_ = *(const gu32x4_*)(kg + (size_t)2 * 64 * UP), k3_ = *(const gu32x4_*)(kg + (size_t)3 * 64 * UP), v1_ = *(const gu32x4_*)(vg + (size_t)1 * 64 * UP), v2_ = *(const gu32x4_*)(vg + (size_t)2 * 64 * UP);
-    kst = *(const gu32x4_*)(kg + (size_t)4 * 64 * UP); vst = *(const gu32x4_*)(vg + (size_t)3 * 64 * UP);
-    *(LAS u32x4*)(lds + ALDS_K + kwo) = k0_; *(LAS u32x4*)(lds + ALDS_K + AK_BYTES + kwo) = k1_; *(LAS u32x4*)(lds + ALDS_V + vwo) = v0_;
+    { const u32x4 k0_ = pre[4], k1_ = pre[5], k2_ = pre[6], k3_ = pre[7];
+      const u32x4 v0_ = pre[8], v1_ = pre[9], v2_ = pre[10];
+      kst = pre[11]; vst = pre[12];
+      *(LAS u32x4*)(lds + ALDS_K + kwo) = k0_; *(LAS u32x4*)(lds + ALDS_K + AK_BYTES + kwo) = k1_; *(LAS u32x4*)(lds + ALDS_K + 2 * AK_BYTES + kwo) = k2_; *(LAS u32x4*)(lds + ALDS_K + 3 * AK_BYTES + kwo) = k3_;
+      *(LAS u32x4*)(lds + ALDS_V + vwo) = v0_; *(LAS u32x4*)(lds + ALDS_V + AV_BYTES + vwo) = v1_; *(LAS u32x4*)(lds + ALDS_V + 2 * AV_BYTES + vwo) = v2_; }
     __syncthreads();
     { LAS const unsigned char* kb_ = lds + ALDS_K + kro;
       bf16x8 k8[8];
@@ -767,9 +785,6 @@
 #pragma unroll
       for (int d0 = 0; d0 < 2; ++d0) { vl[d0] = vtr(vb0_ + d0 * 4096); vh[d0] = vtr(vb0_ + d0 * 4096 + 512); }
     }
-    *(LAS u32x4*)(lds + ALDS_K + 2 * AK_BYTES + kwo) = k2_; *(LAS u32x4*)(lds + ALDS_K + 3 * AK_BYTES + kwo) = k3_;
-    *(LAS u32x4*)(lds + ALDS_V + AV_BYTES + vwo) = v1_; *(LAS u32x4*)(lds + ALDS_V + 2 * AV_BYTES + vwo) = v2_;
-    asm volatile("s_waitcnt lgkmcnt(0)" ::: "memory"); __syncthreads();
 #define A_W5(x) ((x) >= ARING ? (x) - ARING : (x))
 #define A_STEP(t, BAR) do { \
         const int s1_ = A_W5(sv + 1), s2_ = A_W5(sv + 2), s3_ = A_W5(sv + 3), s4_ = A_W5(sv + 4); \
@@ -793,21 +808,13 @@
 #undef A_W5
 #undef KTILE
 #undef VTILE
-    typedef __attribute__((address_space(1))) f32x4 gf32x4_;
-    const float* sg = INP(A, I_SUBG) + layer * 64;
-    const f32x4 g0 = *(const gf32x4_*)(sg + (lane & 7) * 8), g1 = *(const gf32x4_*)(sg + (lane & 7) * 8 + 4);
     {
         LAS const unsigned char* vb_ = lds + ALDS_V + ((NT - 1) % ARING) * AV_BYTES + vro;
-        s16x4 tl_[4][2], th_[4][2];
 #pragma unroll
         for (int ks = 0; ks < 4; ++ks)
 #pragma unroll
-            for (int d0 = 0; d0 < 2; ++d0) { tl_[ks][d0] = vtr(vb_ + d0 * 4096 + ks * 1024); th_[ks][d0] = vtr(vb_ + d0 * 4096 + ks * 1024 + 512); }
-#pragma unroll
-        for (int ks = 0; ks < 4; ++ks)
-#pragma unroll
             for (int d0 = 0; d0 < 2; ++d0) {
-                const s16x4 lo_ = tl_[ks][d0], hi_ = th_[ks][d0];
+                const s16x4 lo_ = vtr(vb_ + d0 * 4096 + ks * 1024), hi_ = vtr(vb_ + d0 * 4096 + ks * 1024 + 512);
                 const bf16x8 vf_ = (bf16x8){lo_[0], lo_[1], lo_[2], lo_[3], hi_[0], hi_[1], hi_[2], hi_[3]};
                 o[0][d0] = __builtin_amdgcn_mfma_f32_32x32x16_bf16(__builtin_bit_cast(bf16x8, PW[0][ks]), vf_, o[0][d0], 0, 0, 0);
                 o[1][d0] = __builtin_amdgcn_mfma_f32_32x32x16_bf16(__builtin_bit_cast(bf16x8, PW[1][ks]), vf_, o[1][d0], 0, 0, 0); }
@@ -816,6 +823,7 @@
             l0 = __builtin_amdgcn_mfma_f32_16x16x32_bf16(__builtin_bit_cast(bf16x8, PW[0][ks]), sel, l0, 0, 0, 0);
             l1 = __builtin_amdgcn_mfma_f32_16x16x32_bf16(__builtin_bit_cast(bf16x8, PW[1][ks]), sel, l1, 0, 0, 0); }
     }
+    attn_preload(A, next_unit, wv, pre);
     asm volatile("s_waitcnt lgkmcnt(0)" ::: "memory"); __syncthreads();
     LAS float* wsf = (LAS float*)(lds + ALDS_WS) + wid * 64;
     if ((lane & 15) < 2) {
@@ -828,7 +836,9 @@
 #pragma unroll
         for (int d0 = 0; d0 < 2; ++d0) stg[row * ASTG_ROW + d0 * 32 + r32] = o[0][d0][r] * i0 - o[1][d0][r] * i1; }
     LDS_WAIT();
+    const float* sg = INP(A, I_SUBG) + layer * 64;
     const int ch = lane & 7;
+    const f32x4 g0 = *(const f32x4*)(sg + ch * 8), g1 = *(const f32x4*)(sg + ch * 8 + 4);
 #pragma unroll
     for (int i = 0; i < 4; ++i) { const int row = i * 8 + (lane >> 3);
         const f32x4 v0 = *(LAS const f32x4*)(stg + row * ASTG_ROW + ch * 8), v1 = *(LAS const f32x4*)(stg + row * ASTG_ROW + ch * 8 + 4);
@@ -840,45 +850,47 @@
 }
 
 
-__device__ __forceinline__ void conv_item(const Args& A, int layer, int item, LAS unsigned char* lds, int wv) {
+__device__ __forceinline__ void conv_item(const Args& A, int layer, int item, LAS unsigned char* lds, int wv, u32x2 (&zr)[16]) {
     int tid = my_tid(wv); const int lane = tid & 63, wave = tid >> 6; unsigned char* ws = A.ws;
     const bf16_t* U = (const bf16_t*)(ws + WS_U); bf16_t* AB = (bf16_t*)(ws + WS_ABUF);
-    const int b = item >> 7, t0 = (item & 127) * 64, c = tid;
+    const int b = item >> 7, t0 = (item & 127) * 64;
     const float* cw = INP(A, I_CW) + (size_t)layer * CONVW * 512;
-    float w[CONVW], prev[CONVW], cur[CONVW], nxt[CONVW];
-#pragma unroll
-    for (int j = 0; j < CONVW; ++j) { w[j] = cw[j * 512 + c]; prev[j] = 0.f; }
-    const float bias = INP(A, I_CB)[layer * 512 + c];
+    typedef __attribute__((address_space(1))) f32x2 gf32x2_; typedef __attribute__((address_space(1))) unsigned gu32_;
+    const int cp = tid & 255, th = tid >> 8;
+    f32x2 w2[CONVW], pv[CONVW], cu[CONVW];
+#pragma unroll
+    for (int j = 0; j < CONVW; ++j) w2[j] = *(const gf32x2_*)(cw + j * 512 + 2 * cp);
+    const f32x2 bias2 = *(const gf32x2_*)(INP(A, I_CB) + layer * 512 + 2 * cp);
     LAS float* T = (LAS float*)lds;
     LAS f32x2* st = (LAS f32x2*)(lds + 64 * 513 * 4);
-    const bf16_t* gin = U + ((size_t)b * SEQ) * UP + 1536 + c;
-    __syncthreads();
-#define CV_LOAD(dst, base) do { unsigned short raw_[CONVW]; \
-        _Pragma("unroll") for (int p = 0; p < CONVW; ++p) { const int r = (base) + p, ti = t0 + r - 15; const int tc = ti < 0 ? 0 : (ti > SEQ - 1 ? SEQ - 1 : ti); raw_[p] = gin[(size_t)tc * UP]; } \
-        _Pragma("unroll") for (int p = 0; p < CONVW; ++p) { const int r = (base) + p, ti = t0 + r - 15; dst[p] = (r < 94 && ti >= 0 && ti < SEQ) ? bf1(raw_[p]) : 0.f; } } while (0)
-    CV_LOAD(prev, 0); CV_LOAD(cur, CONVW);
-    { float s = bias;
-#pragma unroll
-      for (int j = 0; j < CONVW; ++j) s += prev[j] * w[j];
-      T[0 * 513 + c] = s; }
-#pragma unroll 1
-    for (int base = CONVW; base < 3 * CONVW; base += CONVW) {
-        CV_LOAD(nxt, base + CONVW);
-#pragma unroll
-        for (int p = 0; p < CONVW; ++p) {
-            float s = bias;
-#pragma unroll
-            for (int j = 0; j < CONVW; ++j) { const int q = p - 30 + j; s += (q < 0 ? prev[q + CONVW] : cur[q]) * w[j]; }
-            T[(base + p - 30) * 513 + c] = s;
-        }
-#pragma unroll
-        for (int p = 0; p < CONVW; ++p) { prev[p] = cur[p]; cur[p] = nxt[p]; }
-    }
-    { float s = bias;
-#pragma unroll
-      for (int j = 0; j < CONVW; ++j) s += (j < 30 ? prev[j + 1] : cur[0]) * w[j];
-      T[63 * 513 + c] = s; }
-#undef CV_LOAD
+    const bf16_t* gin2 = U + ((size_t)b * SEQ) * UP + 1536 + 2 * cp;
+    __syncthreads();
+    { unsigned rp[CONVW], rc[CONVW];
+#pragma unroll
+      for (int i = 0; i < CONVW; ++i) { const int ti = t0 + th * 32 + i - 15, tc = ti < 0 ? 0 : (ti > SEQ - 1 ? SEQ - 1 : ti); rp[i] = *(const gu32_*)(gin2 + (size_t)tc * UP); }
+#pragma unroll
+      for (int i = 0; i < CONVW; ++i) { const int ti = t0 + th * 32 + CONVW + i - 15, tc = ti < 0 ? 0 : (ti > SEQ - 1 ? SEQ - 1 : ti); rc[i] = *(const gu32_*)(gin2 + (size_t)tc * UP); }
+      { typedef __attribute__((address_space(1))) u32x2 gu32x2_; const int fb = item >> 7, fg = (item >> 5) & 3, fkp = item & 31;
+        const bf16_t* zin = U + (size_t)fb * SEQ * UP + 2048 + fg * 128 + 4 * fkp;
+#pragma unroll
+        for (int na = 0; na < 16; ++na) zr[na] = *(const gu32x2_*)(zin + (size_t)(na * 512 + tid) * UP);
+        __builtin_amdgcn_sched_barrier(0); }
+#pragma unroll
+      for (int i = 0; i < CONVW; ++i) { const int ti = t0 + th * 32 + i - 15; pv[i] = (ti >= 0 && ti < SEQ) ? (f32x2){bflo(rp[i]), bfhi(rp[i])} : (f32x2){0.f, 0.f}; }
+#pragma unroll
+      for (int i = 0; i < CONVW; ++i) { const int ti = t0 + th * 32 + CONVW + i - 15; cu[i] = (ti >= 0 && ti < SEQ) ? (f32x2){bflo(rc[i]), bfhi(rc[i])} : (f32x2){0.f, 0.f}; } }
+    { f32x2 s2 = bias2;
+#pragma unroll
+      for (int j = 0; j < CONVW; ++j) s2 += pv[j] * w2[j];
+      T[(th * 32) * 513 + 2 * cp] = s2.x; T[(th * 32) * 513 + 2 * cp + 1] = s2.y; }
+#pragma unroll
+    for (int p = 0; p < CONVW; ++p) {
+        f32x2 s2 = bias2;
+#pragma unroll
+        for (int j = 0; j < CONVW; ++j) { const int q = 1 + p + j; s2 += (q < CONVW ? pv[q] : cu[q - CONVW]) * w2[j]; }
+        T[(th * 32 + 1 + p) * 513 + 2 * cp] = s2.x; T[(th * 32 + 1 + p) * 513 + 2 * cp + 1] = s2.y;
+    }
+    const int c = tid;
     __syncthreads();
 #pragma unroll
     for (int i = 0; i < 8; ++i) { const int t = wave * 8 + i; float s = 0.f, s2 = 0.f;
@@ -920,7 +932,7 @@
 }
 template <int BITS> __device__ __forceinline__ constexpr int brev(int x) { int r = 0; for (int i = 0; i < BITS; ++i) r |= ((x >> i) & 1) << (BITS - 1 - i); return r; }
 
-__device__ __forceinline__ void fft_item(const Args& A, int item, LAS unsigned char* lds, int wv) {
+__device__ __forceinline__ void fft_item(const Args& A, int item, LAS unsigned char* lds, int wv, const u32x2 (&zr)[16]) {
     int tid = my_tid(wv); unsigned char* ws = A.ws;
     const bf16_t* U = (const bf16_t*)(ws + WS_U); bf16_t* AB = (bf16_t*)(ws + WS_ABUF); const f32x2* tw = (const f32x2*)(ws + WS_TW);
     const int b = item >> 7, g = (item >> 5) & 3, kp = item & 31;
@@ -930,7 +942,7 @@
     {
         f32x2 x0[16], x1[16];
 #pragma unroll
-        for (int na = 0; na < 16; ++na) { const u32x2 raw = *(const u32x2*)(zin + (size_t)(na * 512 + tid) * UP); x0[na] = (f32x2){bflo(raw.x), bfhi(raw.x)}; x1[na] = (f32x2){bflo(raw.y), bfhi(raw.y)}; }
+        for (int na = 0; na < 16; ++na) { const u32x2 raw = zr[na]; x0[na] = (f32x2){bflo(raw.x), bfhi(raw.x)}; x1[na] = (f32x2){bflo(raw.y), bfhi(raw.y)}; }
         fft_dif<16>(x0); fft_dif<16>(x1);
         const int nb = tid >> 5, nc = tid & 31;
 #pragma unroll
@@ -1018,7 +1030,26 @@
     const unsigned cnt = (unsigned)__builtin_popcountll(__ballot(c > 0u)), mine = (unsigned)__builtin_amdgcn_readlane((int)c, (int)x);
     if (lane == 0) { st[0] = mine > 0u ? mine : 1u; st[1] = cnt > 0u ? cnt : 1u; }
 }
-__device__ __forceinline__ void xcd_barrier(const XcdBarrier& b, int tid) {
+__device__ __forceinline__ void window_work(const Args& A, int ph, LAS unsigned char* lds, int wv) {
+    const int layer = ph / NPHASE, p = ph % NPHASE;
+    const int w = p == 1 ? 1 : (p == 2 ? 2 : (p == 4 ? 3 : (p == 5 ? 4 : (p == 6 ? 5 : (p == 7 ? 6 : 0)))));
+    if (w == 0) return;
+    const int tid = my_tid(wv), lane = tid & 63, wave = __builtin_amdgcn_readfirstlane(tid >> 6);
+    const int NSW = (int)gridDim.x * (NWAVES - 1), sw = (int)blockIdx.x * (NWAVES - 1) + wave - 1;
+    LAS float* scr = (LAS float*)(lds + wave * 16384);
+    constexpr int LQ = (PI_LATE + 3) / 4;
+    if (w <= 4) { const int lo = (w - 1) * LQ, hi = lo + LQ < PI_LATE ? lo + LQ : PI_LATE;
+        for (int i = lo + sw; i < hi; i += NSW) prep_item(A, layer, PI_EARLY + i, scr, lane); }
+    if (w >= 3 && layer + 1 < DEPTH) {
+        constexpr int ET = PI_EARLY + PI_FOLD, E34 = 1040, EH = 2 * E34 + (ET - 2 * E34 + 1) / 2;
+        const int lo = w == 3 ? 0 : (w == 4 ? E34 : (w == 5 ? 2 * E34 : EH)), hi = w == 3 ? E34 : (w == 4 ? 2 * E34 : (w == 5 ? EH : ET));
+        const int s0 = w <= 4 ? (sw + NSW - (LQ % NSW)) % NSW : sw;
+        LAS f32x2* cs = (LAS f32x2*)(scr + 64 * 33);
+        if (hi > PI_EARLY) { float s_, c_; sincospif((float)lane * (1.f / 64.f), &s_, &c_); cs[lane] = (f32x2){c_, s_}; sincospif((float)(lane + 64) * (1.f / 64.f), &s_, &c_); cs[lane + 64] = (f32x2){c_, s_}; LDS_WAIT(); }
+        for (int e = lo + s0; e < hi; e += NSW) { if (e < PI_EARLY) prep_item(A, layer + 1, e, scr, lane); else fold_task(A, layer + 1, e - PI_EARLY, cs, lane); }
+    }
+}
+__device__ __forceinline__ void xcd_barrier(const XcdBarrier& b, int tid, const Args& A, int ph, LAS unsigned char* lds, int wv) {
     const bool leader = tid == 0;
     asm volatile("s_waitcnt vmcnt(0)" ::: "memory");
     __syncthreads();
@@ -1026,7 +1057,8 @@
         if (tid < 64) xcd_barrier_complete(b.bar, b.x, tid, b.st);
         __syncthreads();
     }
-    if (leader) {
+    if (tid >= 64) window_work(A, ph, lds, wv);
+    else if (leader) {
         unsigned* bar = b.bar;
         __builtin_amdgcn_s_waitcnt(0);
         const unsigned nloc = b.st[0], nx = b.st[1];
@@ -1041,7 +1073,7 @@
 #pragma unroll
                 for (unsigned j = 0; j < 16; ++j) xb_add(&bar[XB_XGEN(j)], 1u);
                 xb_add(&bar[XB_TOPGEN], 1u);
-            } else XB_SPIN(xb_ld(&bar[XB_TOPGEN]) == tg, bar);
+            } else XB_SPIN(xb_ld(&bar[XB_XGEN(b.x)]) == gen, bar);
             __builtin_amdgcn_fence(__ATOMIC_ACQUIRE, "agent");
             asm volatile("s_waitcnt vmcnt(0)" ::: "memory");
         } else {
@@ -1064,7 +1096,7 @@
     const XcdBarrier xbar = xcd_barrier_post((unsigned*)(A.ws + WS_BAR), bst, threadIdx.x == 0);
     const int G = gridDim.x;
     for (int ph = A.ph_lo; ph < A.ph_hi; ++ph) {
-        if (ph > A.ph_lo && ph % NPHASE != 3 && !(ph % NPHASE == 0 && MK_ONE_LAUNCH)) { if (ph < 0) grid.sync(); else xcd_barrier(xbar, my_tid(wv)); }
+        if (ph > A.ph_lo && ph % NPHASE != 3 && !(ph % NPHASE == 0 && MK_ONE_LAUNCH)) { if (ph < 0) grid.sync(); else xcd_barrier(xbar, my_tid(wv), A, ph, lds, wv); }
         unsigned char* ws = A.ws; asm volatile("" : "+s"(ws));
         int bid = blockIdx.x; asm volatile("" : "+s"(bid));
         bf16_t* XB = (bf16_t*)(ws + WS_XB); bf16_t* AB = (bf16_t*)(ws + WS_ABUF); bf16_t* UU = (bf16_t*)(ws + WS_U); bf16_t* MG = (bf16_t*)(ws + WS_MRG);
@@ -1072,7 +1104,7 @@
         const int layer = ph / NPHASE, p = ph % NPHASE;
         StaticOrder S;
         if (p == 0) {
-            if (PHON(0)) p0_prep(A, layer, lds, G, wv);
+            if (PHON(0) && (layer == 0 || !MK_ONE_LAUNCH)) p0_prep(A, layer, lds, G, wv, !MK_ONE_LAUNCH);
         } else if (p == 1 && PHON(1)) {
             Gemm g{XB, (const bf16_t*)(ws + WS_WIN), M, NIN + NGATE, DM}; StaticOrderT<P1_WGM, 12> S; S.init(M, NIN + NGATE, G, bid);
             EpiInGate E{EpiIn{UU, ssqA, INP(A, I_QNG) + layer * 32, INP(A, I_KNG) + layer * 32, (const f32x2*)(ws + WS_ROPE)}, EpiGate{ws + WS_GATE, ssqA, INP(A, I_BGATE) + layer * NGATE}, ssqA};
@@ -1090,13 +1122,13 @@
                 RFL_F(gqm); RFL_F(gkm); RFL_F(d1); RFL_F(d2);
 #undef RFL_F
                 const float lam_init = 0.8f - 0.6f * expf(-0.3f * (float)layer), lam = expf(d1) - expf(d2) + lam_init, bound = QSCALE * 32.f * gqm * gkm;
-                for (int u = vcu; u < 512; u += G) attn_unit_fast(A, layer, u, lds, bound, lam, lam_init, wv);
+                if (vcu < 512) { u32x4 pre[13]; attn_preload(A, vcu, wv, pre);
+                  for (int u = vcu; u < 512; u += G) { const int nu = u + G < 512 ? u + G : u; attn_unit_fast(A, layer, u, nu, lds, bound, lam, lam_init, wv, pre); } }
 #else
                 for (int u = blockIdx.x; u < 1024; u += G) attn_unit_ref(A, layer, u, lds, wv);
 #endif
             }
-            if (PHON(9)) for (int u = vcu; u < 256; u += G) conv_item(A, layer, u, lds, wv);
-            if (PHON(10)) for (int u = vcu; u < 256; u += G) fft_item(A, u, lds, wv);
+            if (PHON(9) && PHON(10)) for (int u = vcu; u < 256; u += G) { u32x2 zr[16]; conv_item(A, layer, u, lds, wv, zr); fft_item(A, u, lds, wv, zr); }
         } else if (p == 4 && PHON(4)) {
             Gemm g{AB, (const bf16_t*)(ws + WS_WM), M, DM, KMRG}; S.init(M, DM, G, bid);
             EpiMerge E{nullptr, ws + WS_GATE, MG};
```

After: 1.955 ms (median of 3 runs). 1.02x faster.
